# Kernel optimization log

Measured on AMD Instinct MI355X. Metric: run time of the kernel, lower is better.

## Reference

```python
"""Hybrid streaming-encoder layer with parallel head groups (Hymba-style).

Each layer:
  h   = RMSNorm(x)
  P   = h @ w_in   (one combined projection whose columns are partitioned into
        [q | k | v | forget-logits]  for the forgetting-attention group and
        [lru_x | lru_gate]           for the RG-LRU group)
  A   = forgetting attention (FoX): QK-norm softmax attention, frame-causal,
        logits += sum_{s<j<=t} log f_j, f_j = sigmoid(w_f.x_j + b_f), swept in
        128-query blocks against the causal key prefix
  R   = RG-LRU (Griffin): causal depthwise conv (width 4) -> block-diagonal
        gates -> h_t = a_t h_{t-1} + sqrt(1-a_t^2)(i_t x_t) -> * gelu(gate)
  x   = x + concat(RMSNorm(A), RMSNorm(R)) @ w_out
  x   = x + SwiGLU(RMSNorm(x))
Inputs : x (BATCH, SEQ, D_MODEL) float32 plus per-layer parameters stacked on a
         leading DEPTH axis.
Output : (BATCH, SEQ, D_MODEL).
All mixers read only the current and earlier frames, hence are chunk-causal
for chunks of CHUNK frames.
"""
import math
import jax
import jax.numpy as jnp
from jax import lax

D_MODEL = 1024
BATCH = 16
SEQ = 4096
DEPTH = 1

Q_BLOCK = 128
ATT_HEADS = 8
HEAD_DIM = 64
ATT_WIDTH = ATT_HEADS * HEAD_DIM
LRU_WIDTH = D_MODEL - ATT_WIDTH
LRU_BLOCKS = 8
LRU_BLOCK_DIM = LRU_WIDTH // LRU_BLOCKS
CONV_WIDTH = 4
LRU_C = 8.0
D_FF = -(-8 * D_MODEL // (3 * 256)) * 256
IN_WIDTH = 3 * ATT_WIDTH + ATT_HEADS + 2 * LRU_WIDTH
NORM_EPS = 1e-6


def rmsnorm(x, g):
    xf = x.astype(jnp.float32)
    y = xf * lax.rsqrt(jnp.mean(xf * xf, axis=-1, keepdims=True) + NORM_EPS)
    return (y * g.astype(jnp.float32)).astype(x.dtype)


def forgetting_attention(q, k, v, cum_logf):
    """q,k,v: (B,H,S,hd); cum_logf: (B,H,S) float32 inclusive cumsum of log f.
    Frame-causal softmax attention with bias F[t]-F[s]; each 128-query block
    attends only to the key prefix up to its last frame."""
    seq = q.shape[2]
    scale = 1.0 / math.sqrt(HEAD_DIM)
    outs = []
    for start in range(0, seq, Q_BLOCK):
        end = start + Q_BLOCK
        qb = q[:, :, start:end]
        kb = k[:, :, :end]
        vb = v[:, :, :end]
        s = jnp.einsum('bhqd,bhkd->bhqk', qb, kb).astype(jnp.float32) * scale
        s = s + (cum_logf[:, :, start:end, None] - cum_logf[:, :, None, :end])
        mask = jnp.arange(start, end)[:, None] >= jnp.arange(end)[None, :]
        s = jnp.where(mask[None, None], s, -jnp.inf)
        p = jax.nn.softmax(s, axis=-1).astype(vb.dtype)
        outs.append(jnp.einsum('bhqk,bhkd->bhqd', p, vb))
    return jnp.concatenate(outs, axis=2)


def causal_depthwise_conv(x, w, b):
    """x: (B,S,C), w: (CONV_WIDTH,C), b: (C,). Left-padded; w[-1] hits the current frame."""
    seq = x.shape[1]
    xp = jnp.pad(x, ((0, 0), (CONV_WIDTH - 1, 0), (0, 0)))
    y = b
    for j in range(CONV_WIDTH):
        y = y + xp[:, j:j + seq] * w[j]
    return y


def _lin_combine(c1, c2):
    a1, b1 = c1
    a2, b2 = c2
    return a1 * a2, a2 * b1 + b2


def rg_lru(x, w_a, b_a, w_x, b_x, lam):
    """x: (B,S,C). Real-gated linear recurrent unit with block-diagonal gates."""
    bsz, seq, ch = x.shape
    xb = x.reshape(bsz, seq, LRU_BLOCKS, LRU_BLOCK_DIM)
    gate_a = jnp.einsum('bsnd,nde->bsne', xb, w_a).reshape(bsz, seq, ch) + b_a
    gate_x = jnp.einsum('bsnd,nde->bsne', xb, w_x).reshape(bsz, seq, ch) + b_x
    r = jax.nn.sigmoid(gate_a.astype(jnp.float32))
    i = jax.nn.sigmoid(gate_x.astype(jnp.float32))
    log_a = -LRU_C * r * jax.nn.softplus(-lam.astype(jnp.float32))
    a = jnp.exp(log_a)
    u = jnp.sqrt(-jnp.expm1(2.0 * log_a)) * (i * x.astype(jnp.float32))
    _, h = lax.associative_scan(_lin_combine, (a, u), axis=1)
    return h.astype(x.dtype)


def setup_inputs(seed: int = 0) -> dict:
    key = jax.random.key(seed)
    ks = jax.random.split(key, 20)
    f32 = jnp.float32
    nrm = lambda k, shape, s: jax.random.normal(k, shape, f32) * s
    x = jax.random.normal(ks[0], (BATCH, SEQ, D_MODEL), f32)
    norm1_g = 1.0 + nrm(ks[1], (DEPTH, D_MODEL), 0.02)
    w_in = nrm(ks[2], (DEPTH, D_MODEL, IN_WIDTH), D_MODEL ** -0.5)
    q_norm_g = 1.0 + nrm(ks[3], (DEPTH, HEAD_DIM), 0.02)
    k_norm_g = 1.0 + nrm(ks[4], (DEPTH, HEAD_DIM), 0.02)
    b_f = 2.0 + nrm(ks[5], (DEPTH, ATT_HEADS), 0.5)
    conv_w = nrm(ks[6], (DEPTH, CONV_WIDTH, LRU_WIDTH), CONV_WIDTH ** -0.5)
    conv_b = nrm(ks[7], (DEPTH, LRU_WIDTH), 0.01)
    w_a = nrm(ks[8], (DEPTH, LRU_BLOCKS, LRU_BLOCK_DIM, LRU_BLOCK_DIM), LRU_BLOCK_DIM ** -0.5)
    b_a = nrm(ks[9], (DEPTH, LRU_WIDTH), 0.01)
    w_x = nrm(ks[10], (DEPTH, LRU_BLOCKS, LRU_BLOCK_DIM, LRU_BLOCK_DIM), LRU_BLOCK_DIM ** -0.5)
    b_x = nrm(ks[11], (DEPTH, LRU_WIDTH), 0.01)
    ac = jax.random.uniform(ks[12], (DEPTH, LRU_WIDTH), f32, 0.9, 0.999)
    a0 = ac ** (1.0 / LRU_C)
    lam = jnp.log(a0) - jnp.log1p(-a0)
    attn_out_g = 1.0 + nrm(ks[13], (DEPTH, ATT_WIDTH), 0.02)
    lru_out_g = 1.0 + nrm(ks[14], (DEPTH, LRU_WIDTH), 0.02)
    w_out = nrm(ks[15], (DEPTH, D_MODEL, D_MODEL), D_MODEL ** -0.5)
    norm2_g = 1.0 + nrm(ks[16], (DEPTH, D_MODEL), 0.02)
    w_gate = nrm(ks[17], (DEPTH, D_MODEL, D_FF), D_MODEL ** -0.5)
    w_up = nrm(ks[18], (DEPTH, D_MODEL, D_FF), D_MODEL ** -0.5)
    w_down = nrm(ks[19], (DEPTH, D_FF, D_MODEL), D_FF ** -0.5)
    return {"x": x, "norm1_g": norm1_g, "w_in": w_in, "q_norm_g": q_norm_g,
            "k_norm_g": k_norm_g, "b_f": b_f, "conv_w": conv_w, "conv_b": conv_b,
            "w_a": w_a, "b_a": b_a, "w_x": w_x, "b_x": b_x, "lam": lam,
            "attn_out_g": attn_out_g, "lru_out_g": lru_out_g, "w_out": w_out,
            "norm2_g": norm2_g, "w_gate": w_gate, "w_up": w_up, "w_down": w_down}


def reference(x, norm1_g, w_in, q_norm_g, k_norm_g, b_f, conv_w, conv_b, w_a, b_a,
              w_x, b_x, lam, attn_out_g, lru_out_g, w_out, norm2_g, w_gate, w_up,
              w_down):
    bsz, seq, _ = x.shape
    split_at = [ATT_WIDTH, 2 * ATT_WIDTH, 3 * ATT_WIDTH, 3 * ATT_WIDTH + ATT_HEADS,
                3 * ATT_WIDTH + ATT_HEADS + LRU_WIDTH]
    for l in range(DEPTH):
        h = rmsnorm(x, norm1_g[l])
        proj = h @ w_in[l]
        q, k, v, f_logit, lru_x, lru_gate = jnp.split(proj, split_at, axis=-1)

        q = rmsnorm(q.reshape(bsz, seq, ATT_HEADS, HEAD_DIM), q_norm_g[l])
        k = rmsnorm(k.reshape(bsz, seq, ATT_HEADS, HEAD_DIM), k_norm_g[l])
        v = v.reshape(bsz, seq, ATT_HEADS, HEAD_DIM)
        q, k, v = (t.transpose(0, 2, 1, 3) for t in (q, k, v))
        log_f = jax.nn.log_sigmoid(f_logit.astype(jnp.float32) + b_f[l].astype(jnp.float32))
        cum_logf = jnp.cumsum(log_f, axis=1).transpose(0, 2, 1)
        att = forgetting_attention(q, k, v, cum_logf)
        att = att.transpose(0, 2, 1, 3).reshape(bsz, seq, ATT_WIDTH)

        xc = causal_depthwise_conv(lru_x, conv_w[l], conv_b[l])
        hr = rg_lru(xc, w_a[l], b_a[l], w_x[l], b_x[l], lam[l])
        rec = hr * jax.nn.gelu(lru_gate)

        mixed = jnp.concatenate([rmsnorm(att, attn_out_g[l]), rmsnorm(rec, lru_out_g[l])], axis=-1)
        x = x + mixed @ w_out[l]

        h2 = rmsnorm(x, norm2_g[l])
        x = x + (jax.nn.silu(h2 @ w_gate[l]) * (h2 @ w_up[l])) @ w_down[l]
    return x
```

## Files before the change

kernel.hip:

```cpp
#include <hip/hip_runtime.h>
#include <hip/hip_cooperative_groups.h>
#include <cstdio>
#include <cstdint>
namespace cg = cooperative_groups;
namespace pg8 {
#define PG8_LAS __attribute__((address_space(3)))
typedef unsigned short bf16_t;
typedef short bf16x8 __attribute__((ext_vector_type(8)));
typedef float f32x4 __attribute__((ext_vector_type(4)));
typedef unsigned u32x4 __attribute__((ext_vector_type(4)));
constexpr int BM = 256, BK = 64, HALF = 128, HTB = HALF * BK * 2  , STAGE_BYTES = 8 * HTB, NXCD = 8, WGM = 8;

__host__ __device__ __forceinline__ int lds_byte(int r, int c) { const int st = (r >> 4) * 2 + (c >> 5), rr = r & 15, cc = c & 31, ob = rr * 64 + cc * 2; return st * 1024 + (ob ^ (((ob >> 9) & 1) << 5)); }
__host__ __device__ __forceinline__ void stage_rc(int b, int& R, int& C) { const int st = b / 1024, sb = b % 1024, swz = sb ^ (((sb >> 9) & 1) << 5); R = (st >> 1) * 16 + swz / 64; C = (st & 1) * 32 + (swz % 64) / 2; }
__host__ __device__ __forceinline__ int perm32(int rho) { const int n = rho >> 4, i = rho & 15; return 8 * (i >> 2) + 4 * n + (i & 3); }

struct Unit { int pm, pn; };
struct Gemm { const bf16_t* A; const bf16_t* Bt; int M, N, K; };

struct StaticOrder {
    int nM, nN, nwg, G, c;
    __host__ __device__ void init(int M, int N, int G_, int c_) { nM = M / BM; nN = N / BM; nwg = nM * nN; G = G_; c = c_; }
    __host__ __device__ bool next(int i, Unit& u) const {
        const long L = (long)i * G + c; if (L >= nwg) return false;
        int wgid = (int)L; { const int q = nwg / NXCD, r = nwg % NXCD, xcd = wgid % NXCD, off = wgid / NXCD; wgid = (xcd < r ? xcd * (q + 1) : r * (q + 1) + (xcd - r) * q) + off; }
        const int nig = WGM * nN, gid = wgid / nig, fm = gid * WGM, gsz = (nM - fm) < WGM ? (nM - fm) : WGM;
        u.pm = fm + ((wgid % nig) % gsz); u.pn = (wgid % nig) / gsz; return true;
    }
    __device__ __forceinline__ void a_ready(const Unit&) const {}
    __device__ __forceinline__ void done(const Unit&) const {}
};

__device__ __forceinline__ unsigned cvt_pk_bf16(float lo, float hi) { unsigned r; asm volatile("v_cvt_pk_bf16_f32 %0, %1, %2" : "=v"(r) : "v"(lo), "v"(hi)); return r; }
typedef float f32x2 __attribute__((ext_vector_type(2)));
__device__ __forceinline__ float fast_rcp(float x) { return __builtin_amdgcn_rcpf(x); }
__device__ __forceinline__ float fast_exp(float x) { return __builtin_amdgcn_exp2f(x * 1.4426950408889634f); }
template <bool NT = false> __device__ __forceinline__ void stage_rows128(PG8_LAS unsigned char* stg, int fr, int lane, int cA, u32x4 dA, int cB, u32x4 dB, char* g0, size_t pitch) {
    *(PG8_LAS u32x4*)(stg + fr * 128 + ((cA ^ (fr & 7)) << 4)) = dA;
    *(PG8_LAS u32x4*)(stg + fr * 128 + ((cB ^ (fr & 7)) << 4)) = dB;
    const int r = lane >> 3, c = lane & 7;
    const u32x4 v0 = *(const PG8_LAS u32x4*)(stg + r * 128 + ((c ^ r) << 4));
    const u32x4 v1 = *(const PG8_LAS u32x4*)(stg + (r + 8) * 128 + ((c ^ r) << 4));
    if (NT) { __builtin_nontemporal_store(v0, (u32x4*)(g0 + (size_t)r * pitch + c * 16)); __builtin_nontemporal_store(v1, (u32x4*)(g0 + (size_t)(r + 8) * pitch + c * 16)); }
    else { *(u32x4*)(g0 + (size_t)r * pitch + c * 16) = v0; *(u32x4*)(g0 + (size_t)(r + 8) * pitch + c * 16) = v1; }
}
__device__ __forceinline__ void unstage_issue(const char* g0, size_t pitch, int lane, u32x4& v0, u32x4& v1) {
    const int r = lane >> 3, c = lane & 7;
    v0 = __builtin_nontemporal_load((const u32x4*)(g0 + (size_t)r * pitch + c * 16)); v1 = __builtin_nontemporal_load((const u32x4*)(g0 + (size_t)(r + 8) * pitch + c * 16));
}
__device__ __forceinline__ void unstage_take(PG8_LAS unsigned char* stg, int fr, int lane, const u32x4& v0, const u32x4& v1, int cA, u32x4& dA, int cB, u32x4& dB) {
    const int r = lane >> 3, c = lane & 7;
    *(PG8_LAS u32x4*)(stg + r * 128 + ((c ^ r) << 4)) = v0;
    *(PG8_LAS u32x4*)(stg + (r + 8) * 128 + ((c ^ r) << 4)) = v1;
    dA = *(const PG8_LAS u32x4*)(stg + fr * 128 + ((cA ^ (fr & 7)) << 4));
    dB = *(const PG8_LAS u32x4*)(stg + fr * 128 + ((cB ^ (fr & 7)) << 4));
}
__device__ __forceinline__ void stage_rows64(PG8_LAS unsigned char* stg, int fr, int fq, int lane, u32x4 dA, u32x4 dB, char* g0, char* g1, size_t pitch) {
    *(PG8_LAS u32x4*)(stg + fr * 64 + ((fq ^ ((fr >> 1) & 3)) << 4)) = dA;
    *(PG8_LAS u32x4*)(stg + (16 + fr) * 64 + ((fq ^ ((fr >> 1) & 3)) << 4)) = dB;
    const int r = lane >> 2, c = lane & 3;
    const u32x4 v0 = *(const PG8_LAS u32x4*)(stg + r * 64 + ((c ^ ((r >> 1) & 3)) << 4));
    const u32x4 v1 = *(const PG8_LAS u32x4*)(stg + (16 + r) * 64 + ((c ^ ((r >> 1) & 3)) << 4));
    __builtin_nontemporal_store(v0, (u32x4*)(g0 + (size_t)r * pitch + c * 16));
    __builtin_nontemporal_store(v1, (u32x4*)(g1 + (size_t)r * pitch + c * 16));
}
struct EpiProj {
    static constexpr bool PERM = true, AFTER_DRAIN = false;
    bf16_t* base; size_t stride; const float* gq; const float* gk; float qscale; const float* rs1;
    __device__ __forceinline__ void operator()(const f32x4 (&acc)[2][2][4][2], const Unit& u, int wr, int wc, int fr, int fq, PG8_LAS unsigned char* stg, int lane) const {
        const int kind = u.pn >> 1;
        bf16_t* dst = base + (size_t)kind * stride;
        const int rowg = u.pm * BM + wr * 64;
        const int colw = (u.pn & 1) * 256 + 64 * wc;
        float rsv[2][4];
#pragma unroll
        for (int ai = 0; ai < 2; ++ai)
#pragma unroll
            for (int m = 0; m < 4; ++m) rsv[ai][m] = rs1[rowg + ai * HALF + m * 16 + fr];
        if (kind < 2) {
            const float* g = (kind == 0) ? gq : gk; const float sc = (kind == 0) ? qscale : 1.f;
            f32x4 gv[2][2];
#pragma unroll
            for (int bj = 0; bj < 2; ++bj)
#pragma unroll
                for (int n = 0; n < 2; ++n) gv[bj][n] = *(const f32x4*)(g + 32 * bj + 8 * fq + 4 * n) * sc;
#pragma unroll
            for (int ai = 0; ai < 2; ++ai)
#pragma unroll
                for (int m = 0; m < 4; ++m) {
                    float ss = 0.f;
#pragma unroll
                    for (int bj = 0; bj < 2; ++bj)
#pragma unroll
                        for (int n = 0; n < 2; ++n) { const f32x4 x = acc[ai][bj][m][n]; ss += (x[0] * x[0] + x[1] * x[1]) + (x[2] * x[2] + x[3] * x[3]); }
                    ss += __shfl_xor(ss, 16); ss += __shfl_xor(ss, 32);
                    const float r1 = rsv[ai][m], rs = r1 * rsqrtf(r1 * r1 * ss * (1.0f / 64.0f) + 1e-6f);
                    u32x4 w[2];
#pragma unroll
                    for (int bj = 0; bj < 2; ++bj) { const f32x4 v0 = acc[ai][bj][m][0] * rs * gv[bj][0], v1 = acc[ai][bj][m][1] * rs * gv[bj][1];
                        w[bj].x = cvt_pk_bf16(v0[0], v0[1]); w[bj].y = cvt_pk_bf16(v0[2], v0[3]); w[bj].z = cvt_pk_bf16(v1[0], v1[1]); w[bj].w = cvt_pk_bf16(v1[2], v1[3]); }
                    stage_rows128<true>(stg, fr, lane, fq, w[0], 4 + fq, w[1], (char*)(dst + (size_t)(rowg + ai * HALF + m * 16) * 512 + colw), 1024);
                }
        } else {
#pragma unroll
            for (int ai = 0; ai < 2; ++ai)
#pragma unroll
                for (int m = 0; m < 4; ++m) { u32x4 w[2];
#pragma unroll
                    for (int bj = 0; bj < 2; ++bj) { const f32x4 v0 = acc[ai][bj][m][0] * rsv[ai][m], v1 = acc[ai][bj][m][1] * rsv[ai][m];
                        w[bj].x = cvt_pk_bf16(v0[0], v0[1]); w[bj].y = cvt_pk_bf16(v0[2], v0[3]); w[bj].z = cvt_pk_bf16(v1[0], v1[1]); w[bj].w = cvt_pk_bf16(v1[2], v1[3]); }
                    stage_rows128<true>(stg, fr, lane, fq, w[0], 4 + fq, w[1], (char*)(dst + (size_t)(rowg + ai * HALF + m * 16) * 512 + colw), 1024); }
        }
    }
};
struct EpiSwiGLU {
    static constexpr bool PERM = true, AFTER_DRAIN = false;
    bf16_t* O; int ldc; const float* rss;
    __device__ __forceinline__ void operator()(const f32x4 (&acc)[2][2][4][2], const Unit& u, int wr, int wc, int fr, int fq, PG8_LAS unsigned char* stg, int lane) const {
        const int row0 = u.pm * BM + wr * 64 + fr, col0 = u.pn * 128 + wc * 32 + 8 * fq;
        float rsv[2][4];
#pragma unroll
        for (int ai = 0; ai < 2; ++ai)
#pragma unroll
            for (int m = 0; m < 4; ++m) rsv[ai][m] = rsqrtf(rss[row0 + ai * HALF + m * 16] * (1.0f / 1024.0f) + 1e-6f);
#pragma unroll
        for (int ai = 0; ai < 2; ++ai)
#pragma unroll
            for (int mp = 0; mp < 2; ++mp) { u32x4 w[2];
#pragma unroll
                for (int mm = 0; mm < 2; ++mm) { const int m = 2 * mp + mm; f32x4 a[2];
                    const float rs = rsv[ai][m], ce = -1.4426950408889634f * rs, rs2 = rs * rs;
#pragma unroll
                    for (int n = 0; n < 2; ++n) { const f32x4 g = acc[ai][0][m][n], gu = g * acc[ai][1][m][n]; f32x4 e = g * ce;
#pragma unroll
                        for (int i = 0; i < 4; ++i) e[i] = __builtin_amdgcn_exp2f(e[i]);
                        e = e + 1.0f;
#pragma unroll
                        for (int i = 0; i < 4; ++i) e[i] = __builtin_amdgcn_rcpf(e[i]);
                        a[n] = gu * (e * rs2); }
                    w[mm].x = cvt_pk_bf16(a[0][0], a[0][1]); w[mm].y = cvt_pk_bf16(a[0][2], a[0][3]); w[mm].z = cvt_pk_bf16(a[1][0], a[1][1]); w[mm].w = cvt_pk_bf16(a[1][2], a[1][3]); }
                char* g0 = (char*)(O + (size_t)(u.pm * BM + wr * 64 + ai * HALF + 32 * mp) * ldc + u.pn * 128 + wc * 32);
                stage_rows64(stg, fr, fq, lane, w[0], w[1], g0, g0 + (size_t)16 * ldc * 2, (size_t)ldc * 2); }
    }
};
struct EpiResNorm {
    static constexpr bool PERM = true, AFTER_DRAIN = false;
    const bf16_t* base; bf16_t* xb; float* rss; int ldc;
    __device__ __forceinline__ void operator()(const f32x4 (&acc)[2][2][4][2], const Unit& u, int wr, int wc, int fr, int fq, PG8_LAS unsigned char* stg, int lane) const {
        const int rowg = u.pm * BM + wr * 64, colw = u.pn * BM + 64 * wc;
        u32x4 l0[2][4], l1[2][4];
        { const int r = lane >> 3, c = lane & 7; const bf16_t* gp = base + (size_t)rowg * ldc + colw + c * 8;
#pragma unroll
          for (int ai = 0; ai < 2; ++ai)
#pragma unroll
              for (int m = 0; m < 4; ++m) { l0[ai][m] = __builtin_nontemporal_load((const u32x4*)(gp + (size_t)(ai * HALF + m * 16 + r) * ldc)); l1[ai][m] = __builtin_nontemporal_load((const u32x4*)(gp + (size_t)(ai * HALF + m * 16 + r + 8) * ldc)); } }
#pragma unroll
        for (int ai = 0; ai < 2; ++ai)
#pragma unroll
            for (int m = 0; m < 4; ++m) { const int row = rowg + ai * HALF + m * 16 + fr; float ss = 0.f; u32x4 w[2];
                u32x4 rb[2]; unstage_take(stg, fr, lane, l0[ai][m], l1[ai][m], fq, rb[0], 4 + fq, rb[1]);
#pragma unroll
                for (int bj = 0; bj < 2; ++bj) { const u32x4 b = rb[bj]; f32x4 v[2];
                    v[0] = (f32x4){__uint_as_float(b.x << 16), __uint_as_float(b.x & 0xffff0000u), __uint_as_float(b.y << 16), __uint_as_float(b.y & 0xffff0000u)} + acc[ai][bj][m][0];
                    v[1] = (f32x4){__uint_as_float(b.z << 16), __uint_as_float(b.z & 0xffff0000u), __uint_as_float(b.w << 16), __uint_as_float(b.w & 0xffff0000u)} + acc[ai][bj][m][1];
#pragma unroll
                    for (int n = 0; n < 2; ++n) ss += (v[n][0] * v[n][0] + v[n][1] * v[n][1]) + (v[n][2] * v[n][2] + v[n][3] * v[n][3]);
                    w[bj].x = cvt_pk_bf16(v[0][0], v[0][1]); w[bj].y = cvt_pk_bf16(v[0][2], v[0][3]); w[bj].z = cvt_pk_bf16(v[1][0], v[1][1]); w[bj].w = cvt_pk_bf16(v[1][2], v[1][3]); }
                stage_rows128(stg, fr, lane, fq, w[0], 4 + fq, w[1], (char*)(xb + (size_t)(rowg + ai * HALF + m * 16) * ldc + colw), (size_t)ldc * 2);
                ss += __shfl_xor(ss, 16); ss += __shfl_xor(ss, 32);
                if (fq == 0) atomicAdd(rss + row, ss); }
    }
};
struct EpiRes {
    static constexpr bool PERM = true, AFTER_DRAIN = false;
    const bf16_t* base; float* out; int ldc;
    __device__ __forceinline__ void operator()(const f32x4 (&acc)[2][2][4][2], const Unit& u, int wr, int wc, int fr, int fq, PG8_LAS unsigned char* stg, int lane) const {
        u32x4 l0[2][4], l1[2][4];
        { const int r = lane >> 3, c = lane & 7; const bf16_t* gp = base + (size_t)(u.pm * BM + wr * 64) * ldc + u.pn * BM + wc * 32 + (c >> 2) * HALF + (c & 3) * 8;
#pragma unroll
          for (int ai = 0; ai < 2; ++ai)
#pragma unroll
              for (int m = 0; m < 4; ++m) { l0[ai][m] = __builtin_nontemporal_load((const u32x4*)(gp + (size_t)(ai * HALF + m * 16 + r) * ldc)); l1[ai][m] = __builtin_nontemporal_load((const u32x4*)(gp + (size_t)(ai * HALF + m * 16 + r + 8) * ldc)); } }
#pragma unroll
        for (int ai = 0; ai < 2; ++ai)
#pragma unroll
            for (int m = 0; m < 4; ++m) {
                u32x4 rb[2]; unstage_take(stg, fr, lane, l0[ai][m], l1[ai][m], fq, rb[0], 4 + fq, rb[1]);
#pragma unroll
                for (int bj = 0; bj < 2; ++bj) { const u32x4 b = rb[bj];
                    const f32x4 b0 = {__uint_as_float(b.x << 16), __uint_as_float(b.x & 0xffff0000u), __uint_as_float(b.y << 16), __uint_as_float(b.y & 0xffff0000u)};
                    const f32x4 b1 = {__uint_as_float(b.z << 16), __uint_as_float(b.z & 0xffff0000u), __uint_as_float(b.w << 16), __uint_as_float(b.w & 0xffff0000u)};
                    const f32x4 o0 = b0 + acc[ai][bj][m][0], o1 = b1 + acc[ai][bj][m][1];
                    stage_rows128<true>(stg, fr, lane, 2 * fq, __builtin_bit_cast(u32x4, o0), 2 * fq + 1, __builtin_bit_cast(u32x4, o1),
                                  (char*)(out + (size_t)(u.pm * BM + wr * 64 + ai * HALF + m * 16) * ldc + u.pn * BM + bj * HALF + wc * 32), (size_t)ldc * 4); } }
    }
};
template <class Epi, class Sched, bool ALIGN_EPI = false, bool SP2 = false>
__device__ __forceinline__ void gemm_phase(PG8_LAS unsigned char* lds, const Gemm g, const Sched& S, const Epi& E) {
    int tid_ = threadIdx.x; asm volatile("" : "+v"(tid_));
    const int tid = tid_, wid = __builtin_amdgcn_readfirstlane(tid >> 6), lane = tid & 63, wr = wid >> 2, wc = wid & 3, fr = lane & 15, fq = lane >> 4;
    const int K = g.K, nt = K / BK;
    unsigned voffA[2], voffB[2];
#pragma unroll
    for (int i = 0; i < 2; ++i) { int R, C; stage_rc(tid * 16 + i * 8192, R, C); const int Rb = Epi::PERM ? ((R & ~31) + perm32(R & 31)) : R;
        voffA[i] = (unsigned)(R * K + C) * 2u; voffB[i] = (unsigned)(Rb * K + C) * 2u; }
    const size_t kstep = (size_t)(BK * 2);
    const size_t hstep = (size_t)HALF * K * 2;
    const size_t tstep = 2 * hstep;
    const unsigned ldsw = (unsigned)wid * 1024u;
    const int aoff = lds_byte(wr * 64 + fr, fq * 8), boff = lds_byte(wc * 32 + fr, fq * 8);
#define PG8_SA(b, h) (((b) * 2 + (h)) * HTB)
#define PG8_SB(b, h) ((4 + (b) * 2 + (h)) * HTB)
#define PG8_STAGE(bufoff, gbase, voff) do { _Pragma("unroll") for (int _i = 0; _i < 2; ++_i) \
        __builtin_amdgcn_global_load_lds((const unsigned*)((const char*)(gbase) + (voff)[_i]), (PG8_LAS unsigned*)(lds + (bufoff) + ldsw + _i * 8192), 16, 0, 0); } while (0)
#define PG8_LDA(dst, b, h) do { _Pragma("unroll") for (int m = 0; m < 4; ++m) _Pragma("unroll") for (int k = 0; k < 2; ++k) dst[m][k] = *(const PG8_LAS bf16x8*)(lds + PG8_SA(b, h) + aoff + m * 2048 + k * 1024); } while (0)
#define PG8_LDB(dst, b, h) do { _Pragma("unroll") for (int n = 0; n < 2; ++n) _Pragma("unroll") for (int k = 0; k < 2; ++k) dst[n][k] = *(const PG8_LAS bf16x8*)(lds + PG8_SB(b, h) + boff + n * 2048 + k * 1024); } while (0)
#define PG8_MMA(ai, bj, At, Bt) do { __builtin_amdgcn_s_setprio(1); _Pragma("unroll") for (int m = 0; m < 4; ++m) _Pragma("unroll") for (int n = 0; n < 2; ++n) _Pragma("unroll") for (int k = 0; k < 2; ++k) \
        acc[ai][bj][m][n] = __builtin_amdgcn_mfma_f32_16x16x32_bf16(Bt[n][k], At[m][k], acc[ai][bj][m][n], 0, 0, 0); __builtin_amdgcn_s_setprio(0); } while (0)
#define PG8_WAIT_V(n) asm volatile("s_waitcnt vmcnt(" #n ")" ::: "memory")
#define PG8_WAIT_L(n) asm volatile("s_waitcnt lgkmcnt(" #n ")" ::: "memory")
#define PG8_BAR __builtin_amdgcn_s_barrier()
#define PG8_SCHED __builtin_amdgcn_sched_barrier(0)
    Unit cur, nxt; int ui = 0;
    if (!S.next(0, cur)) return;
    f32x4 acc[2][2][4][2];
#pragma unroll
    for (int a = 0; a < 2; ++a)
#pragma unroll
        for (int b = 0; b < 2; ++b)
#pragma unroll
            for (int m = 0; m < 4; ++m)
#pragma unroll
                for (int n = 0; n < 2; ++n) acc[a][b][m][n] = (f32x4){0.f, 0.f, 0.f, 0.f};
    bf16x8 At[4][2], B0[2][2], B1[2][2];
    const char* cA = (const char*)g.A + (size_t)cur.pm * tstep; const char* cB = (const char*)g.Bt + (size_t)cur.pn * tstep;
    S.a_ready(cur);
    if constexpr (SP2) {
        PG8_STAGE(PG8_SB(0, 0), cB, voffB); PG8_STAGE(PG8_SB(0, 1), cB + hstep, voffB); PG8_STAGE(PG8_SA(0, 0), cA, voffA); PG8_STAGE(PG8_SA(0, 1), cA + hstep, voffA);
        if (wr == 1) PG8_BAR;
        PG8_WAIT_V(2); PG8_BAR;
        PG8_STAGE(PG8_SB(1, 0), cB + kstep, voffB); PG8_STAGE(PG8_SA(1, 0), cA + kstep, voffA); PG8_STAGE(PG8_SB(1, 1), cB + hstep + kstep, voffB);
        PG8_WAIT_V(6); PG8_BAR;
    } else {
        PG8_STAGE(PG8_SB(0, 0), cB, voffB); PG8_STAGE(PG8_SA(0, 0), cA, voffA); PG8_STAGE(PG8_SB(0, 1), cB + hstep, voffB); PG8_STAGE(PG8_SA(0, 1), cA + hstep, voffA);
        if (wr == 1) PG8_BAR;
        PG8_WAIT_V(4); PG8_BAR;
        PG8_STAGE(PG8_SB(1, 0), cB + kstep, voffB); PG8_STAGE(PG8_SA(1, 0), cA + kstep, voffA); PG8_STAGE(PG8_SB(1, 1), cB + hstep + kstep, voffB);
        PG8_WAIT_V(6); PG8_BAR;
    }
    for (;;) {
        const bool has_next = S.next(ui + 1, nxt);
        const char* nA = has_next ? (const char*)g.A + (size_t)nxt.pm * tstep : cA; const char* nB = has_next ? (const char*)g.Bt + (size_t)nxt.pn * tstep : cB;
        for (int t = 0; t < nt; t += 2) {
            const bool last = (t == nt - 2);
            const char* a1 = cA + (size_t)(t + 1) * kstep;
            const char* a2 = last ? nA : cA + (size_t)(t + 2) * kstep; const char* b2 = last ? nB : cB + (size_t)(t + 2) * kstep;
            const char* a3 = a2 + kstep; const char* b3 = b2 + kstep;
            if (last && has_next) S.a_ready(nxt);
            if constexpr (SP2) {
            PG8_LDB(B0, 0, 0); PG8_LDB(B1, 0, 1); PG8_SCHED; PG8_LDA(At, 0, 0); PG8_STAGE(PG8_SA(1, 1), a1 + hstep, voffA);
            PG8_WAIT_V(8); PG8_WAIT_L(0); PG8_BAR; PG8_MMA(0, 0, At, B0); PG8_MMA(0, 1, At, B1); PG8_BAR; PG8_SCHED;
            PG8_LDA(At, 0, 1); PG8_STAGE(PG8_SB(0, 0), b2, voffB); PG8_STAGE(PG8_SB(0, 1), b2 + hstep, voffB); PG8_STAGE(PG8_SA(0, 0), a2, voffA);
            PG8_WAIT_V(8); PG8_WAIT_L(0); PG8_BAR; PG8_MMA(1, 0, At, B0); PG8_MMA(1, 1, At, B1); PG8_BAR; PG8_SCHED;
            PG8_LDB(B0, 1, 0); PG8_LDB(B1, 1, 1); PG8_SCHED; PG8_LDA(At, 1, 0); PG8_STAGE(PG8_SA(0, 1), a2 + hstep, voffA);
            PG8_WAIT_V(8); PG8_WAIT_L(0); PG8_BAR; PG8_MMA(0, 0, At, B0); PG8_MMA(0, 1, At, B1); PG8_BAR; PG8_SCHED;
            PG8_LDA(At, 1, 1); PG8_STAGE(PG8_SB(1, 0), b3, voffB); PG8_STAGE(PG8_SB(1, 1), b3 + hstep, voffB); PG8_STAGE(PG8_SA(1, 0), a3, voffA);
            PG8_WAIT_V(8); PG8_WAIT_L(0); PG8_BAR; PG8_MMA(1, 0, At, B0); PG8_MMA(1, 1, At, B1); PG8_BAR; PG8_SCHED;
            } else {
            PG8_LDB(B0, 0, 0); PG8_SCHED; PG8_LDA(At, 0, 0); PG8_STAGE(PG8_SA(1, 1), a1 + hstep, voffA);
            PG8_WAIT_L(8); PG8_BAR; PG8_WAIT_L(0); PG8_MMA(0, 0, At, B0); PG8_BAR; PG8_SCHED;
            PG8_LDB(B1, 0, 1); PG8_STAGE(PG8_SB(0, 0), b2, voffB);
            PG8_BAR; PG8_WAIT_L(0); PG8_MMA(0, 1, At, B1); PG8_BAR;
            PG8_LDA(At, 0, 1); PG8_STAGE(PG8_SA(0, 0), a2, voffA);
            PG8_BAR; PG8_WAIT_L(0); PG8_MMA(1, 0, At, B0); PG8_BAR; PG8_SCHED;
            PG8_STAGE(PG8_SB(0, 1), b2 + hstep, voffB);
            PG8_WAIT_V(6); PG8_BAR; PG8_MMA(1, 1, At, B1); PG8_BAR;
            PG8_LDB(B0, 1, 0); PG8_SCHED; PG8_LDA(At, 1, 0); PG8_STAGE(PG8_SA(0, 1), a2 + hstep, voffA);
            PG8_WAIT_L(8); PG8_BAR; PG8_WAIT_L(0); PG8_MMA(0, 0, At, B0); PG8_BAR; PG8_SCHED;
            PG8_LDB(B1, 1, 1); PG8_STAGE(PG8_SB(1, 0), b3, voffB);
            PG8_BAR; PG8_WAIT_L(0); PG8_MMA(0, 1, At, B1); PG8_BAR;
            PG8_LDA(At, 1, 1); PG8_STAGE(PG8_SA(1, 0), a3, voffA);
            PG8_BAR; PG8_WAIT_L(0); PG8_MMA(1, 0, At, B0); PG8_BAR; PG8_SCHED;
            PG8_STAGE(PG8_SB(1, 1), b3 + hstep, voffB);
            PG8_WAIT_V(6); PG8_BAR; PG8_MMA(1, 1, At, B1); PG8_BAR;
            }
        }
        if constexpr (ALIGN_EPI) { if (wr == 0) PG8_BAR; }
        if constexpr (!Epi::AFTER_DRAIN) { E(acc, cur, wr, wc, fr, fq, lds + STAGE_BYTES + wid * 2048, lane); S.done(cur); }
        if (!has_next) break;
#pragma unroll
        for (int a = 0; a < 2; ++a)
#pragma unroll
            for (int b = 0; b < 2; ++b)
#pragma unroll
                for (int m = 0; m < 4; ++m)
#pragma unroll
                    for (int n = 0; n < 2; ++n) acc[a][b][m][n] = (f32x4){0.f, 0.f, 0.f, 0.f};
        cur = nxt; cA = nA; cB = nB; ++ui;
        if constexpr (ALIGN_EPI) { if (wr == 1) PG8_BAR; }
    }
    PG8_WAIT_V(0);
    if constexpr (!ALIGN_EPI) { if (wr == 0) PG8_BAR; }
    PG8_BAR;
    if constexpr (Epi::AFTER_DRAIN) { E.fused(acc, cur, wr, wc, fr, fq, lds, wid, lane); S.done(cur); }
#undef PG8_SA
#undef PG8_SB
#undef PG8_STAGE
#undef PG8_LDA
#undef PG8_LDB
#undef PG8_MMA
#undef PG8_WAIT_V
#undef PG8_WAIT_L
#undef PG8_BAR
#undef PG8_SCHED
}
}
constexpr int BATCH = 16, SEQ = 4096, DM = 1024, NH = 8, HD = 64, AW = 512, LW = 512, DFF = 2816, INW = 2568;
constexpr int M = BATCH * SEQ;
constexpr int NPROJ = 2560;
constexpr float NORM_EPS = 1e-6f, LOG2E = 1.4426950408889634f;
constexpr float QSCALE = 0.125f * 1.4426950408889634f;
constexpr int NWAVES = 8, NTHREADS = 512;
constexpr int LT = 64, NLT = SEQ / LT;

constexpr size_t MiB = 1u << 20;
constexpr size_t WS_W1 = 0;
constexpr size_t WS_WO = 6 * MiB;
constexpr size_t WS_WGU = 8 * MiB;
constexpr size_t WS_WD = 20 * MiB;
constexpr size_t WS_WG = 26 * MiB;
constexpr size_t WS_LOGF = 27 * MiB;
constexpr size_t WS_F = 29 * MiB;
constexpr size_t WS_AGGA = 31 * MiB, WS_AGGH = 33 * MiB;
constexpr size_t WS_HA = 36 * MiB;
constexpr size_t WS_Q = 164 * MiB;
constexpr size_t SZ_T = 64 * MiB;
constexpr size_t WS_ATT = WS_Q + 5 * SZ_T, WS_HL = WS_Q + 6 * SZ_T, WS_AC = WS_Q + 7 * SZ_T;
constexpr size_t WS_XB = WS_Q;
constexpr size_t WS_ACT = WS_Q + 2 * SZ_T;
constexpr size_t WS_BAR = 35 * MiB + 512 * 1024;
constexpr size_t WS_RSS = 35 * MiB;
constexpr size_t WS_MX = WS_Q + 8 * SZ_T;
constexpr size_t WS_END = WS_MX + 128 * MiB;
constexpr size_t WS_RS1 = 35 * MiB + 640 * 1024;
static_assert(WS_ACT + (size_t)M * DFF * 2 <= WS_END, "act overlay");

#define LAS __attribute__((address_space(3)))
typedef unsigned short bf16;
typedef unsigned u32x4 __attribute__((ext_vector_type(4)));
typedef unsigned u32x2 __attribute__((ext_vector_type(2)));
typedef float f32x4 __attribute__((ext_vector_type(4)));
typedef float f32x16 __attribute__((ext_vector_type(16)));
typedef short bf16x8 __attribute__((ext_vector_type(8)));
typedef short s16x4 __attribute__((ext_vector_type(4)));
__device__ __forceinline__ unsigned pk2(float lo, float hi) { return pg8::cvt_pk_bf16(lo, hi); }
__device__ __forceinline__ float bflo(unsigned w) { return __uint_as_float(w << 16); }
__device__ __forceinline__ float bfhi(unsigned w) { return __uint_as_float(w & 0xffff0000u); }
__device__ __forceinline__ float ex2(float x) { return __builtin_amdgcn_exp2f(x); }
__device__ __forceinline__ float wave_sum(float v) {
#pragma unroll
    for (int o = 1; o < 64; o <<= 1) v += __shfl_xor(v, o);
    return v;
}
__device__ __forceinline__ float sigmoidf_(float z) { return __builtin_amdgcn_rcpf(1.f + ex2(-z * LOG2E)); }

__device__ __forceinline__ void transpose_item(const float* src, int ldw, bf16* dst  , int K, LAS float* scr, int lane, const float* ksc = nullptr  ) {
    if ((ldw & 3) == 0 && (((size_t)src) & 15) == 0) {
        f32x4 v[8];
#pragma unroll
        for (int i = 0; i < 8; ++i) v[i] = *(const f32x4*)(src + (size_t)(8 * i + (lane >> 3)) * ldw + 4 * (lane & 7));
#pragma unroll
        for (int i = 0; i < 8; ++i) { const int kk = 8 * i + (lane >> 3); const float sc = ksc ? ksc[kk] : 1.f;
#pragma unroll
            for (int q = 0; q < 4; ++q) scr[kk * 33 + 4 * (lane & 7) + q] = v[i][q] * sc; }
    } else {
#pragma unroll 8
        for (int i = 0; i < 32; ++i) { const int kk = 2 * i + (lane >> 5); float v = src[(size_t)kk * ldw + (lane & 31)]; if (ksc) v *= ksc[kk]; scr[kk * 33 + (lane & 31)] = v; }
    }
    asm volatile("s_waitcnt lgkmcnt(0)" ::: "memory");
    const int c = lane & 7;
#pragma unroll
    for (int j = 0; j < 4; ++j) { const int n = (lane >> 3) + 8 * j; const LAS float* s = scr + (8 * c) * 33 + n;
        u32x4 o; o.x = pk2(s[0 * 33], s[1 * 33]); o.y = pk2(s[2 * 33], s[3 * 33]); o.z = pk2(s[4 * 33], s[5 * 33]); o.w = pk2(s[6 * 33], s[7 * 33]);
        *(u32x4*)(dst + (size_t)n * K + 8 * c) = o; }
    asm volatile("s_waitcnt lgkmcnt(0)" ::: "memory");
}

struct Params {
    const float* x; const float* norm1_g; const float* w_in; const float* q_g; const float* k_g; const float* b_f; const float* conv_w; const float* conv_b;
    const float* w_a; const float* b_a; const float* w_x; const float* b_x; const float* lam; const float* att_g; const float* lru_g; const float* w_out;
    const float* norm2_g; const float* w_gate; const float* w_up; const float* w_down;
    float* out; unsigned char* ws;
};

__device__ __forceinline__ void p0_weights(const Params& P, LAS unsigned char* lds, int gw, int ngw, int wave, int lane) {
    LAS float* scr = (LAS float*)(lds + wave * 8704);
    bf16* W1 = (bf16*)(P.ws + WS_W1); bf16* WO = (bf16*)(P.ws + WS_WO); bf16* WGU = (bf16*)(P.ws + WS_WGU); bf16* WD = (bf16*)(P.ws + WS_WD); bf16* WG = (bf16*)(P.ws + WS_WG);
    constexpr int I1 = 16 * (NPROJ / 32), I2 = 16 * (DM / 32), I3 = 16 * (2 * DFF / 32), I4 = (DFF / 64) * (DM / 32), I5 = 32;
    for (int it = gw; it < I1 + I2 + I3 + I4 + I5; it += ngw) {
        int r = it;
        if (r < I1) { const int nb = r % (NPROJ / 32), kb = r / (NPROJ / 32), n0 = nb * 32;
            const int pn = n0 >> 8, p = n0 & 255, bj = p >> 7, wc = (p >> 5) & 3; const int L = 256 * pn + 64 * wc + 32 * bj; const int sc = (L < 1536) ? L : L + 8;
            transpose_item(P.w_in + (size_t)(64 * kb) * INW + sc, INW, W1 + (size_t)n0 * DM + 64 * kb, DM, scr, lane, P.norm1_g + 64 * kb); continue; }
        r -= I1;
        if (r < I2) { const int nb = r % (DM / 32), kb = r / (DM / 32), n0 = nb * 32;
            const int pn = n0 >> 8, p = n0 & 255, bj = p >> 7, wc = (p >> 5) & 3; const int L = 256 * pn + 64 * wc + 32 * bj;
            transpose_item(P.w_out + (size_t)(64 * kb) * DM + L, DM, WO + (size_t)n0 * DM + 64 * kb, DM, scr, lane); continue; }
        r -= I2;
        if (r < I3) { const int nb = r % (2 * DFF / 32), kb = r / (2 * DFF / 32), n0 = nb * 32; const int pn = n0 >> 8, p = n0 & 255;
            const float* src = (p < 128) ? (P.w_gate + 128 * pn + p) : (P.w_up + 128 * pn + p - 128);
            transpose_item(src + (size_t)(64 * kb) * DFF, DFF, WGU + (size_t)n0 * DM + 64 * kb, DM, scr, lane, P.norm2_g + 64 * kb); continue; }
        r -= I3;
        if (r < I4) { const int nb = r % (DM / 32), kb = r / (DM / 32);
            transpose_item(P.w_down + (size_t)(64 * kb) * DM + 32 * nb, DM, WD + (size_t)(32 * nb) * DFF + 64 * kb, DFF, scr, lane); continue; }
        r -= I4;
        { const int gn = r >> 1, nb = r & 1; const float* src = ((gn < 8) ? P.w_a : P.w_x) + (size_t)(gn & 7) * 4096 + 32 * nb;
            transpose_item(src, 64, WG + (size_t)gn * 4096 + (size_t)(32 * nb) * 64, 64, scr, lane); }
    }
}

__device__ __forceinline__ void row_pass(const float* src, const float* g, bf16* dst, float* rs1, const float* w_in, const float* b_f, float* logf, int gw, int ngw, int lane) {
    f32x4 wf[4][4][2];
#pragma unroll
    for (int j = 0; j < 4; ++j) { const f32x4 gv = *(const f32x4*)(g + 4 * lane + 256 * j);
#pragma unroll
        for (int i = 0; i < 4; ++i) { const float* wp = w_in + (size_t)(256 * j + 4 * lane + i) * INW + 1536; wf[j][i][0] = *(const f32x4*)wp * gv[i]; wf[j][i][1] = *(const f32x4*)(wp + 4) * gv[i]; } }
    f32x4 nv[4];
    if (gw < M) {
#pragma unroll
        for (int j = 0; j < 4; ++j) nv[j] = __builtin_nontemporal_load((const f32x4*)(src + (size_t)gw * DM) + lane + 64 * j);
    }
    for (int m = gw; m < M; m += ngw) {
        f32x4 v[4]; float s = 0.f;
#pragma unroll
        for (int j = 0; j < 4; ++j) v[j] = nv[j];
        if (m + ngw < M) {
#pragma unroll
            for (int j = 0; j < 4; ++j) nv[j] = __builtin_nontemporal_load((const f32x4*)(src + (size_t)(m + ngw) * DM) + lane + 64 * j);
        }
        unsigned long long* o8 = (unsigned long long*)(dst + (size_t)m * DM) + lane;
#pragma unroll
        for (int j = 0; j < 4; ++j) o8[64 * j] = (unsigned long long)pk2(v[j][0], v[j][1]) | ((unsigned long long)pk2(v[j][2], v[j][3]) << 32);
#pragma unroll
        for (int j = 0; j < 4; ++j) s += (v[j][0] * v[j][0] + v[j][1] * v[j][1]) + (v[j][2] * v[j][2] + v[j][3] * v[j][3]);
        f32x4 a0 = {0.f, 0.f, 0.f, 0.f}, a1 = {0.f, 0.f, 0.f, 0.f};
#pragma unroll
        for (int j = 0; j < 4; ++j)
#pragma unroll
            for (int i = 0; i < 4; ++i) { a0 += wf[j][i][0] * v[j][i]; a1 += wf[j][i][1] * v[j][i]; }
        const float rs = rsqrtf(wave_sum(s) * (1.f / DM) + NORM_EPS);
        float z[8];
#pragma unroll
        for (int hh = 0; hh < 4; ++hh) { z[hh] = wave_sum(a0[hh]); z[4 + hh] = wave_sum(a1[hh]); }
        float zz = z[0];
#pragma unroll
        for (int hh = 1; hh < 8; ++hh) zz = (lane == hh) ? z[hh] : zz;
        if (lane < 8) { zz = zz * rs + b_f[lane]; const float lf = fminf(zz, 0.f) - log1pf(expf(-fabsf(zz)));
            const int b = m / SEQ, s_ = m % SEQ; logf[((size_t)(b * NH + lane)) * SEQ + s_] = lf; }
        if (lane == 8) rs1[m] = rs;
    }
}

__device__ __forceinline__ void cumsum_seq(const float* logf, float* F, int seq, int lane) {
    const f32x4* src = (const f32x4*)(logf + (size_t)seq * SEQ + 64 * lane);
    f32x4 v[16]; float s = 0.f;
#pragma unroll
    for (int i = 0; i < 16; ++i) { v[i] = src[i]; s += (v[i][0] + v[i][1]) + (v[i][2] + v[i][3]); }
    float inc = s;
#pragma unroll
    for (int o = 1; o < 64; o <<= 1) { const float t = __shfl_up(inc, o); if (lane >= o) inc += t; }
    float run = inc - s;
    f32x4* dst = (f32x4*)(F + (size_t)seq * SEQ + 64 * lane);
#pragma unroll
    for (int i = 0; i < 16; ++i) { f32x4 o; run += v[i][0]; o[0] = run; run += v[i][1]; o[1] = run; run += v[i][2]; o[2] = run; run += v[i][3]; o[3] = run; dst[i] = o; }
}

__device__ __forceinline__ void lru_unit(const Params& P, int b, int c, LAS unsigned char* lds, int wave, int lane) {
    const int fr = lane & 15, fq = lane >> 4;
    const bf16* LX = (const bf16*)(P.ws + WS_Q + 3 * SZ_T);
    const bf16* WG = (const bf16*)(P.ws + WS_WG);
    unsigned* HLAC = (unsigned*)(P.ws + WS_HL);
    LAS unsigned char* stg = lds + wave * (64 * 272);
    float* AGGA = (float*)(P.ws + WS_AGGA); float* AGGH = (float*)(P.ws + WS_AGGH);
    const size_t rowbase = (size_t)b * SEQ; const int tb = c * LT;
    float ba[4], bx[4], c8[4];
#pragma unroll
    for (int nn = 0; nn < 4; ++nn) { const int e = 64 * wave + 16 * nn + fr; ba[nn] = P.b_a[e]; bx[nn] = P.b_x[e]; c8[nn] = P.lam[e]; }
    bf16x8 wan[2], wxn[2];
#pragma unroll
    for (int kk = 0; kk < 2; ++kk) { wan[kk] = *(const bf16x8*)(WG + ((size_t)(wave) * 64 + fr) * 64 + 32 * kk + 8 * fq); wxn[kk] = *(const bf16x8*)(WG + ((size_t)(8 + wave) * 64 + fr) * 64 + 32 * kk + 8 * fq); }
    {
        u32x4 lr[9];
#pragma unroll
        for (int i = 0; i < 9; ++i) { const int row = 8 * i + (lane >> 3); const int tt = tb + row - 3; lr[i] = (u32x4){0u, 0u, 0u, 0u};
            if (row < 67 && tt >= 0) lr[i] = __builtin_nontemporal_load((const u32x4*)(LX + (rowbase + tt) * LW + 64 * wave + 8 * (lane & 7))); }
#pragma unroll
        for (int i = 0; i < 9; ++i) { const int row = 8 * i + (lane >> 3); *(LAS u32x4*)(stg + row * 144 + (lane & 7) * 16) = lr[i]; }
    }
    bf16x8 xa[4][2];
#pragma unroll
    for (int kk = 0; kk < 2; ++kk) {
        const int ch0 = 64 * wave + 32 * kk + 8 * fq;
        f32x4 cw[4][2], cb[2];
#pragma unroll
        for (int j = 0; j < 4; ++j) { cw[j][0] = *(const f32x4*)(P.conv_w + j * LW + ch0); cw[j][1] = *(const f32x4*)(P.conv_w + j * LW + ch0 + 4); }
        cb[0] = *(const f32x4*)(P.conv_b + ch0); cb[1] = *(const f32x4*)(P.conv_b + ch0 + 4);
#pragma unroll
        for (int m = 0; m < 4; ++m) {
            const int tl = 16 * (fr >> 2) + 4 * m + (fr & 3);
            u32x4 w[4];
#pragma unroll
            for (int j = 0; j < 4; ++j) w[j] = *(const LAS u32x4*)(stg + (tl + j) * 144 + (32 * kk + 8 * fq) * 2);
            f32x4 a0 = cb[0], a1 = cb[1];
#pragma unroll
            for (int j = 0; j < 4; ++j) {
                a0[0] += bflo(w[j].x) * cw[j][0][0]; a0[1] += bfhi(w[j].x) * cw[j][0][1]; a0[2] += bflo(w[j].y) * cw[j][0][2]; a0[3] += bfhi(w[j].y) * cw[j][0][3];
                a1[0] += bflo(w[j].z) * cw[j][1][0]; a1[1] += bfhi(w[j].z) * cw[j][1][1]; a1[2] += bflo(w[j].w) * cw[j][1][2]; a1[3] += bfhi(w[j].w) * cw[j][1][3]; }
            u32x4 pk; pk.x = pk2(a0[0], a0[1]); pk.y = pk2(a0[2], a0[3]); pk.z = pk2(a1[0], a1[1]); pk.w = pk2(a1[2], a1[3]);
            xa[m][kk] = __builtin_bit_cast(bf16x8, pk);
        }
    }
#pragma unroll
    for (int nn = 0; nn < 4; ++nn) c8[nn] = 8.f * (fmaxf(-c8[nn], 0.f) + log1pf(expf(-fabsf(c8[nn]))));
#pragma unroll
    for (int nn = 0; nn < 4; ++nn) {
        asm volatile("" ::: "memory");
        const int e = 64 * wave + 16 * nn + fr;
        bf16x8 wa[2], wx[2];
#pragma unroll
        for (int kk = 0; kk < 2; ++kk) { wa[kk] = wan[kk]; wx[kk] = wxn[kk]; }
        if (nn < 3) {
#pragma unroll
            for (int kk = 0; kk < 2; ++kk) { wan[kk] = *(const bf16x8*)(WG + ((size_t)(wave) * 64 + 16 * (nn + 1) + fr) * 64 + 32 * kk + 8 * fq); wxn[kk] = *(const bf16x8*)(WG + ((size_t)(8 + wave) * 64 + 16 * (nn + 1) + fr) * 64 + 32 * kk + 8 * fq); }
        }
        bf16x8 idm[2];
#pragma unroll
        for (int kk = 0; kk < 2; ++kk) {
            const int idx = 16 * nn + fr - 32 * kk - 8 * fq;
            bf16x8 t;
#pragma unroll
            for (int i = 0; i < 8; ++i) t[i] = (idx == i) ? (short)0x3F80 : (short)0;
            idm[kk] = t;
        }
        float hl[16], al[16]; float H = 0.f, A = 1.f;
#pragma unroll
        for (int m = 0; m < 4; ++m) {
            f32x4 ga = {0.f, 0.f, 0.f, 0.f}, gx = ga, xc = ga;
#pragma unroll
            for (int kk = 0; kk < 2; ++kk) {
                ga = __builtin_amdgcn_mfma_f32_16x16x32_bf16(xa[m][kk], wa[kk], ga, 0, 0, 0);
                gx = __builtin_amdgcn_mfma_f32_16x16x32_bf16(xa[m][kk], wx[kk], gx, 0, 0, 0);
                xc = __builtin_amdgcn_mfma_f32_16x16x32_bf16(xa[m][kk], idm[kk], xc, 0, 0, 0);
            }
#pragma unroll
            for (int jj = 0; jj < 4; ++jj) {
                const float r = sigmoidf_(ga[jj] + ba[nn]), ig = sigmoidf_(gx[jj] + bx[nn]);
                const float la = -c8[nn] * r;
                const float a = ex2(la * LOG2E);
                const float t2 = 2.f * la;
                const float om = (t2 > -0.004f) ? -t2 * (1.f + 0.5f * t2) : (1.f - a * a);
                const float uu = __builtin_amdgcn_sqrtf(om) * (ig * xc[jj]);
                A *= a; H = a * H + uu; hl[4 * m + jj] = H; al[4 * m + jj] = A;
            }
        }
        float Ai = A, Hi = H;
        { const float Ap = __shfl_up(Ai, 16), Hp = __shfl_up(Hi, 16); if (fq >= 1) { Hi = Ai * Hp + Hi; Ai = Ai * Ap; } }
        { const float Ap = __shfl_up(Ai, 32), Hp = __shfl_up(Hi, 32); if (fq >= 2) { Hi = Ai * Hp + Hi; Ai = Ai * Ap; } }
        float Pin = __shfl_up(Ai, 16), Hin = __shfl_up(Hi, 16); if (fq == 0) { Pin = 1.f; Hin = 0.f; }
#pragma unroll
        for (int k = 0; k < 16; ++k) {
            const float hv = hl[k] + al[k] * Hin, av = al[k] * Pin;
            *(LAS unsigned*)(stg + (16 * fq + k) * 272 + (16 * nn + fr) * 4) = pk2(hv, av);
        }
        if (fq == 3) { const size_t ao = ((size_t)b * NLT + c) * LW + e; AGGA[ao] = Ai; AGGH[ao] = Hi; }
    }
#pragma unroll 4
    for (int k = 0; k < 16; ++k) { const int row = 4 * k + (lane >> 4), ch = lane & 15;
        const u32x4 w = *(const LAS u32x4*)(stg + row * 272 + ch * 16);
        __builtin_nontemporal_store(w, (u32x4*)(HLAC + (rowbase + tb + row) * LW + 64 * wave + 4 * ch)); }
}

namespace att {
constexpr int KST = 144, VST = 192, KB = 64 * KST, VB = 64 * VST, BUF = KB + VB + 256;
constexpr int OST = 2 * BUF, OSTW = 32 * 144;
typedef short v4i16_t __attribute__((ext_vector_type(4)));
__device__ __forceinline__ s16x4 vtr(const LAS unsigned char* p) { return __builtin_bit_cast(s16x4, __builtin_amdgcn_ds_read_tr16_b64_v4i16((LAS v4i16_t*)p)); }
__device__ __forceinline__ float max3f(float a, float b, float c) { float r; asm("v_max3_f32 %0, %1, %2, %3" : "=v"(r) : "v"(a), "v"(b), "v"(c)); return r; }
struct TileRegs { u32x4 k, v; float f; };
struct UnitPre { bf16x8 qf[4]; float Fref, Fend; TileRegs t; };
__device__ __forceinline__ void unit_of(int i, int G, int& b, int& h, int& qb) { const int rest = i >> 4, r = i & 15; qb = ((i / G) & 1) ? r : 15 - r; b = rest & 15; h = rest >> 4; }
__device__ __forceinline__ TileRegs load_tile(const bf16* kg, const bf16* vg, const float* F, int j, int tid) {
    TileRegs t; t.k = *(const u32x4*)(kg + (size_t)(64 * j) * AW); t.v = *(const u32x4*)(vg + (size_t)(64 * j) * AW); t.f = 0.f; if (tid < 64) t.f = F[64 * j + tid]; return t; }
__device__ __forceinline__ void store_tile(LAS unsigned char* bb, const TileRegs& t, float Fref, int krow, int kch, int tid) {
    *(LAS u32x4*)(bb + krow * KST + kch * 16) = t.k; *(LAS u32x4*)(bb + KB + krow * VST + kch * 16) = t.v; if (tid < 64) ((LAS float*)(bb + KB + VB))[tid] = (Fref - t.f) * LOG2E; }
__device__ __forceinline__ UnitPre prefetch_unit(const Params& P, int b, int h, int qb, int tid, int wave, int lane) {
    UnitPre u; const int r32 = lane & 31, hi = lane >> 5, t0 = qb * 256, NT = (t0 + 256) / 64; const size_t rowbase = (size_t)b * SEQ;
    const bf16* Q = (const bf16*)(P.ws + WS_Q); const bf16* K = (const bf16*)(P.ws + WS_Q + SZ_T); const bf16* V = (const bf16*)(P.ws + WS_Q + 2 * SZ_T);
    const float* F = (const float*)(P.ws + WS_F) + ((size_t)b * NH + h) * SEQ;
    const bf16* qp = Q + (rowbase + t0 + 32 * wave + r32) * AW + h * HD + 8 * hi;
#pragma unroll
    for (int ds = 0; ds < 4; ++ds) u.qf[ds] = __builtin_nontemporal_load((const bf16x8*)(qp + 16 * ds));
    u.Fref = F[t0]; const int jl = (lane < NT) ? lane : (NT - 1); u.Fend = F[64 * jl + 63];
    const int krow = tid >> 3, kch = tid & 7;
    u.t = load_tile(K + (rowbase + krow) * AW + h * HD + kch * 8, V + (rowbase + krow) * AW + h * HD + kch * 8, F, NT - 1, tid);
    return u;
}
__device__ __forceinline__ void attn_phase(const Params& P, LAS unsigned char* lds, int bx, int G, int tid, int wave, int lane, float skip_thr) {
    const int r32 = lane & 31, hi = lane >> 5, krow = tid >> 3, kch = tid & 7;
    const int NU = BATCH * NH * 16;
    const int pr = (r32 & ~12) | ((r32 & 4) << 1) | ((r32 & 8) >> 1);
    const int koff = pr * KST + 16 * hi;
    const int voff = (8 * hi + ((lane & 15) >> 2)) * VST + (16 * ((lane >> 4) & 1) + 4 * (lane & 3)) * 2;
    if (bx >= NU) return;
    int b, h, qb; unit_of(bx, G, b, h, qb);
    UnitPre pre = prefetch_unit(P, b, h, qb, tid, wave, lane);
    for (int i = bx; i < NU; i += G) {
        const bf16* K = (const bf16*)(P.ws + WS_Q + SZ_T); const bf16* V = (const bf16*)(P.ws + WS_Q + 2 * SZ_T);
        bf16* O = (bf16*)(P.ws + WS_ATT); const float* F = (const float*)(P.ws + WS_F) + ((size_t)b * NH + h) * SEQ;
        const size_t rowbase = (size_t)b * SEQ; const int t0 = qb * 256;
        const int qpos = t0 + 32 * wave + r32;
        const int NT = (t0 + 256) / 64;
        bf16x8 qf[4];
#pragma unroll
        for (int ds = 0; ds < 4; ++ds) qf[ds] = pre.qf[ds];
        const float Fref = pre.Fref;
        int j0;
        {
            const float bl = (Fref - pre.Fend) * LOG2E;
            const unsigned long long mk = __ballot((lane < NT) && (bl >= skip_thr));
            j0 = mk ? (int)__builtin_ctzll(mk) : (NT - 1);
            j0 = __builtin_amdgcn_readfirstlane(j0);
            if (j0 > NT - 4) j0 = NT - 4;
        }
        const bf16* kg = K + (rowbase + krow) * AW + h * HD + kch * 8;
        const bf16* vg = V + (rowbase + krow) * AW + h * HD + kch * 8;
        store_tile(lds, pre.t, Fref, krow, kch, tid);
        TileRegs n1 = load_tile(kg, vg, F, NT - 2, tid);
        __syncthreads();
        int nb = b, nh = h, nqb = qb;
        if (i + G < NU) { unit_of(i + G, G, nb, nh, nqb); pre = prefetch_unit(P, nb, nh, nqb, tid, wave, lane); }
        f32x16 o0 = {}, o1 = {}; float mrun = -1e30f, lrun = 0.f;
        for (int j = NT - 1; j >= j0; --j) {
            const int cur = (NT - 1 - j) & 1;
            TileRegs n2 = n1;
            if (j - 2 >= j0) n2 = load_tile(kg, vg, F, j - 2, tid);
            if (64 * j <= t0 + 32 * wave) {
                const LAS unsigned char* bb = lds + cur * BUF;
                const LAS float* Bl = (const LAS float*)(bb + KB + VB);
                f32x16 p0, p1;
#pragma unroll
                for (int g = 0; g < 4; ++g) { const f32x4 t = *(const LAS f32x4*)(Bl + 8 * hi + 16 * (g >> 1) + 4 * (g & 1)); const f32x4 u = *(const LAS f32x4*)(Bl + 32 + 8 * hi + 16 * (g >> 1) + 4 * (g & 1));
#pragma unroll
                    for (int q = 0; q < 4; ++q) { p0[4 * g + q] = t[q]; p1[4 * g + q] = u[q]; } }
#pragma unroll
                for (int ds = 0; ds < 4; ++ds) {
                    const bf16x8 k0 = *(const LAS bf16x8*)(bb + koff + 32 * ds), k1 = *(const LAS bf16x8*)(bb + koff + 32 * KST + 32 * ds);
                    p0 = __builtin_amdgcn_mfma_f32_32x32x16_bf16(k0, qf[ds], p0, 0, 0, 0);
                    p1 = __builtin_amdgcn_mfma_f32_32x32x16_bf16(k1, qf[ds], p1, 0, 0, 0);
                }
                if (64 * j + 63 > t0 + 32 * wave) {
                    const int kq = qpos - 64 * j;
#pragma unroll
                    for (int jj = 0; jj < 16; ++jj) { const int kl = 8 * hi + (jj & 7) + 16 * (jj >> 3); if (kl > kq) p0[jj] = -INFINITY; if (kl + 32 > kq) p1[jj] = -INFINITY; }
                }
                float ma = max3f(p0[0], p0[1], p1[0]), mb = max3f(p0[2], p0[3], p1[1]); ma = max3f(ma, p1[2], p1[3]);
#pragma unroll
                for (int jj = 4; jj < 16; jj += 4) { ma = max3f(ma, p0[jj], p0[jj + 1]); mb = max3f(mb, p0[jj + 2], p0[jj + 3]); ma = max3f(ma, p1[jj], p1[jj + 1]); mb = max3f(mb, p1[jj + 2], p1[jj + 3]); }
                float mx = max3f(ma, mb, mb);
                mx = max3f(mx, __shfl_xor(mx, 32), mx);
                if (__any(mx > mrun + 8.f)) {
                    const float mnew = max3f(mrun, mx, mx), alpha = ex2(mrun - mnew);
                    mrun = mnew; lrun *= alpha;
#pragma unroll
                    for (int jj = 0; jj < 16; ++jj) { o0[jj] *= alpha; o1[jj] *= alpha; }
                }
                p0 = p0 - mrun; p1 = p1 - mrun;
#pragma unroll
                for (int jj = 0; jj < 16; ++jj) { p0[jj] = ex2(p0[jj]); p1[jj] = ex2(p1[jj]); }
                { const f32x16 sv = p0 + p1; const f32x4 s4 = (f32x4){sv[0], sv[1], sv[2], sv[3]} + (f32x4){sv[4], sv[5], sv[6], sv[7]} + (f32x4){sv[8], sv[9], sv[10], sv[11]} + (f32x4){sv[12], sv[13], sv[14], sv[15]};
                  lrun += (s4[0] + s4[1]) + (s4[2] + s4[3]); }
                bf16x8 pb[4];
#pragma unroll
                for (int c = 0; c < 4; ++c) { u32x4 w;
                    if (c < 2) { w.x = pk2(p0[8 * c], p0[8 * c + 1]); w.y = pk2(p0[8 * c + 2], p0[8 * c + 3]); w.z = pk2(p0[8 * c + 4], p0[8 * c + 5]); w.w = pk2(p0[8 * c + 6], p0[8 * c + 7]); }
                    else { const int c2 = c - 2; w.x = pk2(p1[8 * c2], p1[8 * c2 + 1]); w.y = pk2(p1[8 * c2 + 2], p1[8 * c2 + 3]); w.z = pk2(p1[8 * c2 + 4], p1[8 * c2 + 5]); w.w = pk2(p1[8 * c2 + 6], p1[8 * c2 + 7]); }
                    pb[c] = __builtin_bit_cast(bf16x8, w); }
                const LAS unsigned char* vb = bb + KB + voff;
#pragma unroll
                for (int c = 0; c < 4; ++c) {
                    const s16x4 a0 = vtr(vb + (16 * c) * VST), a1 = vtr(vb + (16 * c + 4) * VST);
                    const s16x4 b0 = vtr(vb + (16 * c) * VST + 64), b1 = vtr(vb + (16 * c + 4) * VST + 64);
                    const bf16x8 va = {a0[0], a0[1], a0[2], a0[3], a1[0], a1[1], a1[2], a1[3]};
                    const bf16x8 vb2 = {b0[0], b0[1], b0[2], b0[3], b1[0], b1[1], b1[2], b1[3]};
                    o0 = __builtin_amdgcn_mfma_f32_32x32x16_bf16(va, pb[c], o0, 0, 0, 0);
                    o1 = __builtin_amdgcn_mfma_f32_32x32x16_bf16(vb2, pb[c], o1, 0, 0, 0);
                }
            }
            if (j > j0) store_tile(lds + (cur ^ 1) * BUF, n1, Fref, krow, kch, tid);
            n1 = n2;
            __syncthreads();
        }
        const float lt = lrun + __shfl_xor(lrun, 32);
        const float inv = 1.f / lt;
        LAS unsigned char* stg = lds + OST + wave * OSTW;
#pragma unroll
        for (int g = 0; g < 4; ++g) {
            u32x2 w0, w1;
            w0.x = pk2(o0[4 * g] * inv, o0[4 * g + 1] * inv); w0.y = pk2(o0[4 * g + 2] * inv, o0[4 * g + 3] * inv);
            w1.x = pk2(o1[4 * g] * inv, o1[4 * g + 1] * inv); w1.y = pk2(o1[4 * g + 2] * inv, o1[4 * g + 3] * inv);
            *(LAS u32x2*)(stg + r32 * 144 + (8 * g + 4 * hi) * 2) = w0; *(LAS u32x2*)(stg + r32 * 144 + (32 + 8 * g + 4 * hi) * 2) = w1;
        }
        bf16* ow = O + (rowbase + t0 + 32 * wave) * AW + h * HD;
#pragma unroll
        for (int q = 0; q < 4; ++q) { const int row = 8 * q + (lane >> 3), ch = lane & 7;
            const u32x4 v = *(const LAS u32x4*)(stg + row * 144 + ch * 16);
            __builtin_nontemporal_store(v, (u32x4*)(ow + (size_t)row * AW + ch * 8)); }
        b = nb; h = nh; qb = nqb;
    }
}
}

__device__ __forceinline__ void mix_superunit(const Params& P, int su, LAS unsigned char* lds, int tid, int wave, int lane) {
    const int b = su >> 4, c0 = 4 * (su & 15);
    const bf16* ATT = (const bf16*)(P.ws + WS_ATT); const unsigned* HLAC = (const unsigned*)(P.ws + WS_HL);
    const bf16* LG = (const bf16*)(P.ws + WS_Q + 4 * SZ_T); bf16* MX = (bf16*)(P.ws + WS_MX);
    const float* AGGA = (const float*)(P.ws + WS_AGGA) + (size_t)b * NLT * LW + tid; const float* AGGH = (const float*)(P.ws + WS_AGGH) + (size_t)b * NLT * LW + tid;
    LAS float* carr = (LAS float*)lds;
    float carry = 0.f;
    {
        int c = 0;
        for (; c + 8 <= c0; c += 8) { float a[8], h[8];
#pragma unroll
            for (int i = 0; i < 8; ++i) { a[i] = AGGA[(c + i) * LW]; h[i] = AGGH[(c + i) * LW]; }
#pragma unroll
            for (int i = 0; i < 8; ++i) carry = h[i] + a[i] * carry; }
        if (c < c0) { float a[4], h[4];
#pragma unroll
            for (int i = 0; i < 4; ++i) { a[i] = AGGA[(c + i) * LW]; h[i] = AGGH[(c + i) * LW]; }
#pragma unroll
            for (int i = 0; i < 4; ++i) carry = h[i] + a[i] * carry; }
    }
    f32x4 ga[2], gr[2];
    ga[0] = *(const f32x4*)(P.att_g + 8 * lane); ga[1] = *(const f32x4*)(P.att_g + 8 * lane + 4);
    gr[0] = *(const f32x4*)(P.lru_g + 8 * lane); gr[1] = *(const f32x4*)(P.lru_g + 8 * lane + 4);
    for (int cc = 0; cc < 4; ++cc) {
        const int c = c0 + cc;
        const float nA = AGGA[c * LW], nH = AGGH[c * LW];
        carr[tid] = carry; __syncthreads();
        const f32x4 cr0 = *(const LAS f32x4*)(carr + 8 * lane), cr1 = *(const LAS f32x4*)(carr + 8 * lane + 4);
        const float crv[8] = {cr0[0], cr0[1], cr0[2], cr0[3], cr1[0], cr1[1], cr1[2], cr1[3]};
#pragma unroll 1
        for (int rg = 0; rg < 2; ++rg) {
            u32x4 wa[4], wg[4], wp[4][2];
#pragma unroll
            for (int r = 0; r < 4; ++r) { const size_t row = (size_t)b * SEQ + c * LT + 8 * wave + 4 * rg + r;
                wa[r] = __builtin_nontemporal_load((const u32x4*)(ATT + row * AW + 8 * lane)); wg[r] = __builtin_nontemporal_load((const u32x4*)(LG + row * LW + 8 * lane));
                wp[r][0] = __builtin_nontemporal_load((const u32x4*)(HLAC + row * LW + 8 * lane)); wp[r][1] = __builtin_nontemporal_load((const u32x4*)(HLAC + row * LW + 8 * lane + 4)); }
#pragma unroll
            for (int r = 0; r < 4; ++r) { const size_t row = (size_t)b * SEQ + c * LT + 8 * wave + 4 * rg + r;
                float av[8], rv[8];
#pragma unroll
                for (int i = 0; i < 4; ++i) { av[2 * i] = bflo(wa[r][i]); av[2 * i + 1] = bfhi(wa[r][i]);
                    const unsigned p0 = wp[r][i >> 1][2 * (i & 1)], p1 = wp[r][i >> 1][2 * (i & 1) + 1];
                    const float h0 = bflo(p0) + bfhi(p0) * crv[2 * i], h1 = bflo(p1) + bfhi(p1) * crv[2 * i + 1];
                    const float g0 = bflo(wg[r][i]), g1 = bfhi(wg[r][i]);
                    const float y0 = 0.7978845608f * (g0 + 0.044715f * g0 * g0 * g0), y1 = 0.7978845608f * (g1 + 0.044715f * g1 * g1 * g1);
                    rv[2 * i] = h0 * g0 * sigmoidf_(2.f * y0); rv[2 * i + 1] = h1 * g1 * sigmoidf_(2.f * y1); }
                float sa = 0.f, sr = 0.f;
#pragma unroll
                for (int i = 0; i < 8; ++i) { sa += av[i] * av[i]; sr += rv[i] * rv[i]; }
                sa = wave_sum(sa); sr = wave_sum(sr);
                const float ra = rsqrtf(sa * (1.f / AW) + NORM_EPS), rr = rsqrtf(sr * (1.f / LW) + NORM_EPS);
                u32x4 oa, orr;
                oa.x = pk2(av[0] * ra * ga[0][0], av[1] * ra * ga[0][1]); oa.y = pk2(av[2] * ra * ga[0][2], av[3] * ra * ga[0][3]);
                oa.z = pk2(av[4] * ra * ga[1][0], av[5] * ra * ga[1][1]); oa.w = pk2(av[6] * ra * ga[1][2], av[7] * ra * ga[1][3]);
                orr.x = pk2(rv[0] * rr * gr[0][0], rv[1] * rr * gr[0][1]); orr.y = pk2(rv[2] * rr * gr[0][2], rv[3] * rr * gr[0][3]);
                orr.z = pk2(rv[4] * rr * gr[1][0], rv[5] * rr * gr[1][1]); orr.w = pk2(rv[6] * rr * gr[1][2], rv[7] * rr * gr[1][3]);
                *(u32x4*)(MX + row * DM + 8 * lane) = oa; *(u32x4*)(MX + row * DM + AW + 8 * lane) = orr;
            }
        }
        carry = nH + nA * carry;
        __syncthreads();
    }
}

#define XB_TMO      128
#define XB_XCNT(j)  (256  + 64 * (j))
#define XB_XSUB(j)  (1280 + 64 * (j))
#define XB_XGEN(j)  (2304 + 64 * (j))
#define XB_TOP      3328
#define XB_TOPGEN   3392
#define XCD_BAR_WORDS 3456
#define XB_SPIN_CAP (1u << 18)

__device__ __forceinline__ unsigned xb_ld(unsigned* p)              { return __hip_atomic_load(p, __ATOMIC_RELAXED, __HIP_MEMORY_SCOPE_AGENT); }
__device__ __forceinline__ unsigned xb_add(unsigned* p, unsigned v) { return __hip_atomic_fetch_add(p, v, __ATOMIC_RELAXED, __HIP_MEMORY_SCOPE_AGENT); }
__device__ __forceinline__ unsigned xb_xcc_id() { return (unsigned)__builtin_amdgcn_s_getreg((3 << 11) | 20) & 0xFu; }
#define XB_SPIN(cond, bar) do { unsigned _sp = 0; while (cond) { __builtin_amdgcn_s_sleep(1); \
    if ((++_sp & 255u) == 0u) { if (xb_ld(&(bar)[XB_TMO])) break; if (_sp > XB_SPIN_CAP) { atomicAdd(&(bar)[XB_TMO], 1u); break; } } } } while (0)

struct XcdBarrier {
    unsigned* bar; unsigned x;
    volatile LAS unsigned* st;
};

__device__ __forceinline__ XcdBarrier xcd_barrier_post(unsigned* bar, volatile LAS unsigned* st) {
    XcdBarrier b; b.bar = bar; b.x = xb_xcc_id(); b.st = st;
    if (threadIdx.x == 0) (void)xb_add(&bar[XB_XCNT(b.x)], 1u);
    return b;
}
__device__ __forceinline__ void xcd_barrier_complete(unsigned* bar, unsigned x, unsigned& nloc, unsigned& nx) {
    const unsigned G = gridDim.x * gridDim.y * gridDim.z;
    unsigned sum, cnt, mine, sp = 0u;
    for (;;) {
        sum = 0u; cnt = 0u; mine = 0u;
#pragma unroll
        for (unsigned j = 0; j < 16; ++j) { const unsigned c = xb_ld(&bar[XB_XCNT(j)]); sum += c; cnt += (c > 0u) ? 1u : 0u; mine = (j == x) ? c : mine; }
        if (sum == G) break;
        __builtin_amdgcn_s_sleep(1);
        if ((++sp & 255u) == 0u) { if (xb_ld(&bar[XB_TMO])) break; if (sp > XB_SPIN_CAP) { atomicAdd(&bar[XB_TMO], 1u); break; } }
    }
    nloc = mine > 0u ? mine : 1u; nx = cnt > 0u ? cnt : 1u;
}

__device__ __forceinline__ void xcd_barrier(const XcdBarrier& b) {
    asm volatile("s_waitcnt vmcnt(0)" ::: "memory");
    __syncthreads();
    if (threadIdx.x == 0) {
        unsigned* bar = b.bar;
        __builtin_amdgcn_s_waitcnt(0);
        unsigned nloc = b.st[0], nx = b.st[1];
        if (nloc == 0u) { xcd_barrier_complete(bar, b.x, nloc, nx); b.st[0] = nloc; b.st[1] = nx; }
        const unsigned old = xb_add(&bar[XB_XSUB(b.x)], 1u);
        const unsigned gen = old / nloc;
        if (old + 1u == (gen + 1u) * nloc) {
            __builtin_amdgcn_fence(__ATOMIC_RELEASE, "agent");
            asm volatile("s_waitcnt vmcnt(0)" ::: "memory");
            const unsigned og = xb_add(&bar[XB_TOP], 1u);
            const unsigned tg = og / nx;
            if (og + 1u == (tg + 1u) * nx) xb_add(&bar[XB_TOPGEN], 1u);
            else XB_SPIN(xb_ld(&bar[XB_TOPGEN]) == tg, bar);
            __builtin_amdgcn_fence(__ATOMIC_ACQUIRE, "agent");
            xb_add(&bar[XB_XGEN(b.x)], 1u);
            asm volatile("s_waitcnt vmcnt(0)" ::: "memory");
        } else {
            XB_SPIN(xb_ld(&bar[XB_XGEN(b.x)]) == gen, bar);
            __builtin_amdgcn_fence(__ATOMIC_ACQUIRE, "agent");
            asm volatile("s_waitcnt vmcnt(0)" ::: "memory");
        }
    }
    __syncthreads();
}

#ifndef REP_P0
#define REP_P0 1
#endif
#ifndef REP_LRU
#define REP_LRU 1
#endif
#ifndef REP_ATT
#define REP_ATT 1
#endif
#ifndef REP_MIX
#define REP_MIX 1
#endif
#ifndef REP_G4
#define REP_G4 1
#endif
constexpr int LDS_BARST = 147456;
constexpr int LDS_BYTES = 147456 + 256;
__global__ void __launch_bounds__(NTHREADS) hymba_fwd(Params P) {
    extern __shared__ __attribute__((aligned(16))) unsigned char lds_raw[];
    LAS unsigned char* lds = (LAS unsigned char*)lds_raw;
    cg::grid_group grid = cg::this_grid();
    const int tid = threadIdx.x, lane = tid & 63, wave = __builtin_amdgcn_readfirstlane(tid >> 6);
    const int G = gridDim.x, bx = blockIdx.x;
    const int gw = bx * NWAVES + wave, ngw = G * NWAVES;
    bf16* HA = (bf16*)(P.ws + WS_HA);
    volatile LAS unsigned* barst = (volatile LAS unsigned*)(lds + LDS_BARST);
    if (tid < 2) barst[tid] = 0u;
    if (bx == 0) for (int i = tid; i < XCD_BAR_WORDS; i += NTHREADS) ((unsigned*)(P.ws + WS_BAR))[i] = 0u;
    __syncthreads();
    grid.sync();
    const XcdBarrier xbar = xcd_barrier_post((unsigned*)(P.ws + WS_BAR), barst);

    p0_weights(P, lds, gw, ngw, wave, lane);
    for (int i = bx * NTHREADS + tid; i < M; i += G * NTHREADS) ((float*)(P.ws + WS_RSS))[i] = 0.f;
    for (int rep = 0; rep < REP_P0; ++rep) row_pass(P.x, P.norm1_g, HA, (float*)(P.ws + WS_RS1), P.w_in, P.b_f, (float*)(P.ws + WS_LOGF), gw, ngw, lane);
    xcd_barrier(xbar);

    if (wave == 0) for (int s = bx; s < BATCH * NH; s += G) cumsum_seq((const float*)(P.ws + WS_LOGF), (float*)(P.ws + WS_F), s, lane);
    {
        pg8::Gemm g{HA, (const pg8::bf16_t*)(P.ws + WS_W1), M, NPROJ, DM}; pg8::StaticOrder S; S.init(M, NPROJ, G, bx);
        pg8::EpiProj E{(pg8::bf16_t*)(P.ws + WS_Q), SZ_T / 2, P.q_g, P.k_g, QSCALE, (const float*)(P.ws + WS_RS1)};
        pg8::gemm_phase<pg8::EpiProj, pg8::StaticOrder, true, true>(lds, g, S, E);
    }
    xcd_barrier(xbar);

    for (int rep = 0; rep < REP_LRU; ++rep) for (int u = bx; u < BATCH * NLT; u += G) lru_unit(P, u / NLT, u % NLT, lds, wave, lane);
    __syncthreads();
    {
        float gqm = 0.f, gkm = 0.f;
        gqm = fabsf(P.q_g[lane]); gkm = fabsf(P.k_g[lane]);
#pragma unroll
        for (int o = 1; o < 64; o <<= 1) { gqm = fmaxf(gqm, __shfl_xor(gqm, o)); gkm = fmaxf(gkm, __shfl_xor(gkm, o)); }
        const float skip_thr = -(2.f * 1.05f * 8.f * gqm * gkm * LOG2E + 40.f);
        for (int rep = 0; rep < REP_ATT; ++rep) att::attn_phase(P, lds, bx, G, tid, wave, lane, skip_thr);
    }
    xcd_barrier(xbar);

    for (int rep = 0; rep < REP_MIX; ++rep) for (int su = bx; su < BATCH * 16; su += G) mix_superunit(P, su, lds, tid, wave, lane);
    xcd_barrier(xbar);

    {
        pg8::Gemm g{(const pg8::bf16_t*)(P.ws + WS_MX), (const pg8::bf16_t*)(P.ws + WS_WO), M, DM, DM}; pg8::StaticOrder S; S.init(M, DM, G, bx);
        pg8::EpiResNorm E{(const pg8::bf16_t*)HA, (pg8::bf16_t*)(P.ws + WS_XB), (float*)(P.ws + WS_RSS), DM};
        pg8::gemm_phase<pg8::EpiResNorm, pg8::StaticOrder, true, true>(lds, g, S, E);
    }
    xcd_barrier(xbar);

    {
        pg8::Gemm g{(const pg8::bf16_t*)(P.ws + WS_XB), (const pg8::bf16_t*)(P.ws + WS_WGU), M, 2 * DFF, DM}; pg8::StaticOrder S; S.init(M, 2 * DFF, G, bx);
        pg8::EpiSwiGLU E{(pg8::bf16_t*)(P.ws + WS_ACT), DFF, (const float*)(P.ws + WS_RSS)};
        for (int rep = 0; rep < REP_G4; ++rep) pg8::gemm_phase<pg8::EpiSwiGLU, pg8::StaticOrder, true, true>(lds, g, S, E);
    }
    xcd_barrier(xbar);

    {
        pg8::Gemm g{(const pg8::bf16_t*)(P.ws + WS_ACT), (const pg8::bf16_t*)(P.ws + WS_WD), M, DM, DFF}; pg8::StaticOrder S; S.init(M, DM, G, bx);
        pg8::EpiRes E{(const pg8::bf16_t*)(P.ws + WS_XB), P.out, DM};
        pg8::gemm_phase<pg8::EpiRes, pg8::StaticOrder, true, true>(lds, g, S, E);
    }
}

extern "C" void kernel_launch(void* const* d_in, const int* in_sizes, int n_in, void* d_out, int out_size, void* d_ws, size_t ws_size, hipStream_t stream) {
    static int grid = 0;
    if (grid == 0) {
        if (n_in != 20 || in_sizes[0] != M * DM || out_size != M * DM || ws_size < WS_END) { fprintf(stderr, "kernel_launch: unexpected shapes (n_in %d, ws %zu)\n", n_in, ws_size); grid = -1; return; }
        int dev = 0, cus = 0, per_cu = 0;
        (void)hipGetDevice(&dev); (void)hipDeviceGetAttribute(&cus, hipDeviceAttributeMultiprocessorCount, dev);
        (void)hipFuncSetAttribute((const void*)hymba_fwd, hipFuncAttributeMaxDynamicSharedMemorySize, LDS_BYTES);
        if (hipOccupancyMaxActiveBlocksPerMultiprocessor(&per_cu, (const void*)hymba_fwd, NTHREADS, LDS_BYTES) != hipSuccess || per_cu < 1) { fprintf(stderr, "kernel_launch: occupancy query failed (%d)\n", per_cu); grid = -1; return; }
        grid = cus * per_cu;
    }
    if (grid < 0) return;
    Params p{};
    const float** pp = (const float**)&p;
    for (int i = 0; i < 20; ++i) pp[i] = (const float*)d_in[i];
    p.out = (float*)d_out; p.ws = (unsigned char*)d_ws;
    void* args[] = {&p};
    hipError_t e = hipLaunchCooperativeKernel((const void*)hymba_fwd, dim3(grid), dim3(NTHREADS), args, LDS_BYTES, stream);
    if (e != hipSuccess) fprintf(stderr, "cooperative launch failed: %s (grid %d)\n", hipGetErrorString(e), grid);
}
```

Before: 1.768 ms.

## Apply RMSNorm in row pass, read fp32 residual, process two query tiles per wave

The row pass now normalizes and applies the gain before the bf16 store, so the projection epilogue no longer needs per-row scales and the gain is dropped from the W_in transpose. The residual epilogue reads the original fp32 x instead of the bf16 normalized copy, and the mix output reuses the HA buffer to shrink the workspace. Attention is restructured so each wave handles two 32-query groups (half as many units), with softmax and masking factored into helpers and an explicit nop for MFMA hazards. bf16 packing now uses a compiler convert builtin. Together these change numerics slightly and alter attention scheduling, raising register pressure.

New measurement: 1.752 ms (median of 2 runs). About the same (-0.9%).

```diff
diff --git a/kernel.hip b/kernel.hip
--- a/kernel.hip
+++ b/kernel.hip
@@ -66,17 +66,12 @@
 }
 struct EpiProj {
     static constexpr bool PERM = true, AFTER_DRAIN = false;
-    bf16_t* base; size_t stride; const float* gq; const float* gk; float qscale; const float* rs1;
+    bf16_t* base; size_t stride; const float* gq; const float* gk; float qscale;
     __device__ __forceinline__ void operator()(const f32x4 (&acc)[2][2][4][2], const Unit& u, int wr, int wc, int fr, int fq, PG8_LAS unsigned char* stg, int lane) const {
         const int kind = u.pn >> 1;
         bf16_t* dst = base + (size_t)kind * stride;
         const int rowg = u.pm * BM + wr * 64;
         const int colw = (u.pn & 1) * 256 + 64 * wc;
-        float rsv[2][4];
-#pragma unroll
-        for (int ai = 0; ai < 2; ++ai)
-#pragma unroll
-            for (int m = 0; m < 4; ++m) rsv[ai][m] = rs1[rowg + ai * HALF + m * 16 + fr];
         if (kind < 2) {
             const float* g = (kind == 0) ? gq : gk; const float sc = (kind == 0) ? qscale : 1.f;
             f32x4 gv[2][2];
@@ -94,7 +89,7 @@
 #pragma unroll
                         for (int n = 0; n < 2; ++n) { const f32x4 x = acc[ai][bj][m][n]; ss += (x[0] * x[0] + x[1] * x[1]) + (x[2] * x[2] + x[3] * x[3]); }
                     ss += __shfl_xor(ss, 16); ss += __shfl_xor(ss, 32);
-                    const float r1 = rsv[ai][m], rs = r1 * rsqrtf(r1 * r1 * ss * (1.0f / 64.0f) + 1e-6f);
+                    const float rs = rsqrtf(ss * (1.0f / 64.0f) + 1e-6f);
                     u32x4 w[2];
 #pragma unroll
                     for (int bj = 0; bj < 2; ++bj) { const f32x4 v0 = acc[ai][bj][m][0] * rs * gv[bj][0], v1 = acc[ai][bj][m][1] * rs * gv[bj][1];
@@ -107,7 +102,7 @@
 #pragma unroll
                 for (int m = 0; m < 4; ++m) { u32x4 w[2];
 #pragma unroll
-                    for (int bj = 0; bj < 2; ++bj) { const f32x4 v0 = acc[ai][bj][m][0] * rsv[ai][m], v1 = acc[ai][bj][m][1] * rsv[ai][m];
+                    for (int bj = 0; bj < 2; ++bj) { const f32x4 v0 = acc[ai][bj][m][0], v1 = acc[ai][bj][m][1];
                         w[bj].x = cvt_pk_bf16(v0[0], v0[1]); w[bj].y = cvt_pk_bf16(v0[2], v0[3]); w[bj].z = cvt_pk_bf16(v1[0], v1[1]); w[bj].w = cvt_pk_bf16(v1[2], v1[3]); }
                     stage_rows128<true>(stg, fr, lane, fq, w[0], 4 + fq, w[1], (char*)(dst + (size_t)(rowg + ai * HALF + m * 16) * 512 + colw), 1024); }
         }
@@ -145,30 +140,30 @@
 };
 struct EpiResNorm {
     static constexpr bool PERM = true, AFTER_DRAIN = false;
-    const bf16_t* base; bf16_t* xb; float* rss; int ldc;
+    const float* base; bf16_t* xb; float* rss; int ldc;
     __device__ __forceinline__ void operator()(const f32x4 (&acc)[2][2][4][2], const Unit& u, int wr, int wc, int fr, int fq, PG8_LAS unsigned char* stg, int lane) const {
         const int rowg = u.pm * BM + wr * 64, colw = u.pn * BM + 64 * wc;
-        u32x4 l0[2][4], l1[2][4];
-        { const int r = lane >> 3, c = lane & 7; const bf16_t* gp = base + (size_t)rowg * ldc + colw + c * 8;
-#pragma unroll
-          for (int ai = 0; ai < 2; ++ai)
-#pragma unroll
-              for (int m = 0; m < 4; ++m) { l0[ai][m] = __builtin_nontemporal_load((const u32x4*)(gp + (size_t)(ai * HALF + m * 16 + r) * ldc)); l1[ai][m] = __builtin_nontemporal_load((const u32x4*)(gp + (size_t)(ai * HALF + m * 16 + r + 8) * ldc)); } }
 #pragma unroll
         for (int ai = 0; ai < 2; ++ai)
 #pragma unroll
-            for (int m = 0; m < 4; ++m) { const int row = rowg + ai * HALF + m * 16 + fr; float ss = 0.f; u32x4 w[2];
-                u32x4 rb[2]; unstage_take(stg, fr, lane, l0[ai][m], l1[ai][m], fq, rb[0], 4 + fq, rb[1]);
-#pragma unroll
-                for (int bj = 0; bj < 2; ++bj) { const u32x4 b = rb[bj]; f32x4 v[2];
-                    v[0] = (f32x4){__uint_as_float(b.x << 16), __uint_as_float(b.x & 0xffff0000u), __uint_as_float(b.y << 16), __uint_as_float(b.y & 0xffff0000u)} + acc[ai][bj][m][0];
-                    v[1] = (f32x4){__uint_as_float(b.z << 16), __uint_as_float(b.z & 0xffff0000u), __uint_as_float(b.w << 16), __uint_as_float(b.w & 0xffff0000u)} + acc[ai][bj][m][1];
-#pragma unroll
-                    for (int n = 0; n < 2; ++n) ss += (v[n][0] * v[n][0] + v[n][1] * v[n][1]) + (v[n][2] * v[n][2] + v[n][3] * v[n][3]);
-                    w[bj].x = cvt_pk_bf16(v[0][0], v[0][1]); w[bj].y = cvt_pk_bf16(v[0][2], v[0][3]); w[bj].z = cvt_pk_bf16(v[1][0], v[1][1]); w[bj].w = cvt_pk_bf16(v[1][2], v[1][3]); }
-                stage_rows128(stg, fr, lane, fq, w[0], 4 + fq, w[1], (char*)(xb + (size_t)(rowg + ai * HALF + m * 16) * ldc + colw), (size_t)ldc * 2);
-                ss += __shfl_xor(ss, 16); ss += __shfl_xor(ss, 32);
-                if (fq == 0) atomicAdd(rss + row, ss); }
+            for (int mp = 0; mp < 2; ++mp) {
+                u32x4 ld[2][2][2];
+#pragma unroll
+                for (int mm = 0; mm < 2; ++mm)
+#pragma unroll
+                    for (int bj = 0; bj < 2; ++bj) unstage_issue((const char*)(base + (size_t)(rowg + ai * HALF + (2 * mp + mm) * 16) * ldc + colw + 32 * bj), (size_t)ldc * 4, lane, ld[mm][bj][0], ld[mm][bj][1]);
+#pragma unroll
+                for (int mm = 0; mm < 2; ++mm) { const int m = 2 * mp + mm; const int row = rowg + ai * HALF + m * 16 + fr; float ss = 0.f; u32x4 w[2];
+#pragma unroll
+                    for (int bj = 0; bj < 2; ++bj) { u32x4 xa, xb2; unstage_take(stg, fr, lane, ld[mm][bj][0], ld[mm][bj][1], 2 * fq, xa, 2 * fq + 1, xb2);
+                        f32x4 v[2]; v[0] = __builtin_bit_cast(f32x4, xa) + acc[ai][bj][m][0]; v[1] = __builtin_bit_cast(f32x4, xb2) + acc[ai][bj][m][1];
+#pragma unroll
+                        for (int n = 0; n < 2; ++n) ss += (v[n][0] * v[n][0] + v[n][1] * v[n][1]) + (v[n][2] * v[n][2] + v[n][3] * v[n][3]);
+                        w[bj].x = cvt_pk_bf16(v[0][0], v[0][1]); w[bj].y = cvt_pk_bf16(v[0][2], v[0][3]); w[bj].z = cvt_pk_bf16(v[1][0], v[1][1]); w[bj].w = cvt_pk_bf16(v[1][2], v[1][3]); }
+                    stage_rows128(stg, fr, lane, fq, w[0], 4 + fq, w[1], (char*)(xb + (size_t)(rowg + ai * HALF + m * 16) * ldc + colw), (size_t)ldc * 2);
+                    ss += __shfl_xor(ss, 16); ss += __shfl_xor(ss, 32);
+                    if (fq == 0) atomicAdd(rss + row, ss); }
+                asm volatile("" ::: "memory"); }
     }
 };
 struct EpiRes {
@@ -340,9 +335,7 @@
 constexpr size_t WS_ACT = WS_Q + 2 * SZ_T;
 constexpr size_t WS_BAR = 35 * MiB + 512 * 1024;
 constexpr size_t WS_RSS = 35 * MiB;
-constexpr size_t WS_MX = WS_Q + 8 * SZ_T;
-constexpr size_t WS_END = WS_MX + 128 * MiB;
-constexpr size_t WS_RS1 = 35 * MiB + 640 * 1024;
+constexpr size_t WS_END = WS_Q + 8 * SZ_T;
 static_assert(WS_ACT + (size_t)M * DFF * 2 <= WS_END, "act overlay");
 
 #define LAS __attribute__((address_space(3)))
@@ -353,7 +346,8 @@
 typedef float f32x16 __attribute__((ext_vector_type(16)));
 typedef short bf16x8 __attribute__((ext_vector_type(8)));
 typedef short s16x4 __attribute__((ext_vector_type(4)));
-__device__ __forceinline__ unsigned pk2(float lo, float hi) { return pg8::cvt_pk_bf16(lo, hi); }
+typedef float f32x2_t __attribute__((ext_vector_type(2))); typedef __bf16 bf16x2_t __attribute__((ext_vector_type(2)));
+__device__ __forceinline__ unsigned pk2(float lo, float hi) { const f32x2_t v = {lo, hi}; return __builtin_bit_cast(unsigned, __builtin_convertvector(v, bf16x2_t)); }
 __device__ __forceinline__ float bflo(unsigned w) { return __uint_as_float(w << 16); }
 __device__ __forceinline__ float bfhi(unsigned w) { return __uint_as_float(w & 0xffff0000u); }
 __device__ __forceinline__ float ex2(float x) { return __builtin_amdgcn_exp2f(x); }
@@ -401,7 +395,7 @@
         int r = it;
         if (r < I1) { const int nb = r % (NPROJ / 32), kb = r / (NPROJ / 32), n0 = nb * 32;
             const int pn = n0 >> 8, p = n0 & 255, bj = p >> 7, wc = (p >> 5) & 3; const int L = 256 * pn + 64 * wc + 32 * bj; const int sc = (L < 1536) ? L : L + 8;
-            transpose_item(P.w_in + (size_t)(64 * kb) * INW + sc, INW, W1 + (size_t)n0 * DM + 64 * kb, DM, scr, lane, P.norm1_g + 64 * kb); continue; }
+            transpose_item(P.w_in + (size_t)(64 * kb) * INW + sc, INW, W1 + (size_t)n0 * DM + 64 * kb, DM, scr, lane); continue; }
         r -= I1;
         if (r < I2) { const int nb = r % (DM / 32), kb = r / (DM / 32), n0 = nb * 32;
             const int pn = n0 >> 8, p = n0 & 255, bj = p >> 7, wc = (p >> 5) & 3; const int L = 256 * pn + 64 * wc + 32 * bj;
@@ -419,12 +413,18 @@
     }
 }
 
-__device__ __forceinline__ void row_pass(const float* src, const float* g, bf16* dst, float* rs1, const float* w_in, const float* b_f, float* logf, int gw, int ngw, int lane) {
+template <bool LOGF>
+__device__ __forceinline__ void row_pass(const float* src, const float* g, bf16* dst, const float* w_in, const float* b_f, float* logf, int gw, int ngw, int lane) {
+    f32x4 gv[4];
+#pragma unroll
+    for (int j = 0; j < 4; ++j) gv[j] = *(const f32x4*)(g + 4 * lane + 256 * j);
     f32x4 wf[4][4][2];
-#pragma unroll
-    for (int j = 0; j < 4; ++j) { const f32x4 gv = *(const f32x4*)(g + 4 * lane + 256 * j);
-#pragma unroll
-        for (int i = 0; i < 4; ++i) { const float* wp = w_in + (size_t)(256 * j + 4 * lane + i) * INW + 1536; wf[j][i][0] = *(const f32x4*)wp * gv[i]; wf[j][i][1] = *(const f32x4*)(wp + 4) * gv[i]; } }
+    if (LOGF) {
+#pragma unroll
+        for (int j = 0; j < 4; ++j)
+#pragma unroll
+            for (int i = 0; i < 4; ++i) { const float* wp = w_in + (size_t)(256 * j + 4 * lane + i) * INW + 1536; wf[j][i][0] = *(const f32x4*)wp; wf[j][i][1] = *(const f32x4*)(wp + 4); }
+    }
     f32x4 nv[4];
     if (gw < M) {
 #pragma unroll
@@ -438,26 +438,29 @@
 #pragma unroll
             for (int j = 0; j < 4; ++j) nv[j] = __builtin_nontemporal_load((const f32x4*)(src + (size_t)(m + ngw) * DM) + lane + 64 * j);
         }
+#pragma unroll
+        for (int j = 0; j < 4; ++j) s += (v[j][0] * v[j][0] + v[j][1] * v[j][1]) + (v[j][2] * v[j][2] + v[j][3] * v[j][3]);
+        const float rs = rsqrtf(wave_sum(s) * (1.f / DM) + NORM_EPS);
+#pragma unroll
+        for (int j = 0; j < 4; ++j) v[j] = v[j] * rs * gv[j];
         unsigned long long* o8 = (unsigned long long*)(dst + (size_t)m * DM) + lane;
 #pragma unroll
         for (int j = 0; j < 4; ++j) o8[64 * j] = (unsigned long long)pk2(v[j][0], v[j][1]) | ((unsigned long long)pk2(v[j][2], v[j][3]) << 32);
-#pragma unroll
-        for (int j = 0; j < 4; ++j) s += (v[j][0] * v[j][0] + v[j][1] * v[j][1]) + (v[j][2] * v[j][2] + v[j][3] * v[j][3]);
-        f32x4 a0 = {0.f, 0.f, 0.f, 0.f}, a1 = {0.f, 0.f, 0.f, 0.f};
-#pragma unroll
-        for (int j = 0; j < 4; ++j)
-#pragma unroll
-            for (int i = 0; i < 4; ++i) { a0 += wf[j][i][0] * v[j][i]; a1 += wf[j][i][1] * v[j][i]; }
-        const float rs = rsqrtf(wave_sum(s) * (1.f / DM) + NORM_EPS);
-        float z[8];
-#pragma unroll
-        for (int hh = 0; hh < 4; ++hh) { z[hh] = wave_sum(a0[hh]); z[4 + hh] = wave_sum(a1[hh]); }
-        float zz = z[0];
-#pragma unroll
-        for (int hh = 1; hh < 8; ++hh) zz = (lane == hh) ? z[hh] : zz;
-        if (lane < 8) { zz = zz * rs + b_f[lane]; const float lf = fminf(zz, 0.f) - log1pf(expf(-fabsf(zz)));
-            const int b = m / SEQ, s_ = m % SEQ; logf[((size_t)(b * NH + lane)) * SEQ + s_] = lf; }
-        if (lane == 8) rs1[m] = rs;
+        if (LOGF) {
+            f32x4 a0 = {0.f, 0.f, 0.f, 0.f}, a1 = {0.f, 0.f, 0.f, 0.f};
+#pragma unroll
+            for (int j = 0; j < 4; ++j)
+#pragma unroll
+                for (int i = 0; i < 4; ++i) { a0 += wf[j][i][0] * v[j][i]; a1 += wf[j][i][1] * v[j][i]; }
+            float z[8];
+#pragma unroll
+            for (int hh = 0; hh < 4; ++hh) { z[hh] = wave_sum(a0[hh]); z[4 + hh] = wave_sum(a1[hh]); }
+            float zz = z[0];
+#pragma unroll
+            for (int hh = 1; hh < 8; ++hh) zz = (lane == hh) ? z[hh] : zz;
+            if (lane < 8) { zz += b_f[lane]; const float lf = fminf(zz, 0.f) - log1pf(expf(-fabsf(zz)));
+                const int b = m / SEQ, s_ = m % SEQ; logf[((size_t)(b * NH + lane)) * SEQ + s_] = lf; }
+        }
     }
 }
 
@@ -593,129 +596,130 @@
     TileRegs t; t.k = *(const u32x4*)(kg + (size_t)(64 * j) * AW); t.v = *(const u32x4*)(vg + (size_t)(64 * j) * AW); t.f = 0.f; if (tid < 64) t.f = F[64 * j + tid]; return t; }
 __device__ __forceinline__ void store_tile(LAS unsigned char* bb, const TileRegs& t, float Fref, int krow, int kch, int tid) {
     *(LAS u32x4*)(bb + krow * KST + kch * 16) = t.k; *(LAS u32x4*)(bb + KB + krow * VST + kch * 16) = t.v; if (tid < 64) ((LAS float*)(bb + KB + VB))[tid] = (Fref - t.f) * LOG2E; }
-__device__ __forceinline__ UnitPre prefetch_unit(const Params& P, int b, int h, int qb, int tid, int wave, int lane) {
-    UnitPre u; const int r32 = lane & 31, hi = lane >> 5, t0 = qb * 256, NT = (t0 + 256) / 64; const size_t rowbase = (size_t)b * SEQ;
-    const bf16* Q = (const bf16*)(P.ws + WS_Q); const bf16* K = (const bf16*)(P.ws + WS_Q + SZ_T); const bf16* V = (const bf16*)(P.ws + WS_Q + 2 * SZ_T);
-    const float* F = (const float*)(P.ws + WS_F) + ((size_t)b * NH + h) * SEQ;
-    const bf16* qp = Q + (rowbase + t0 + 32 * wave + r32) * AW + h * HD + 8 * hi;
-#pragma unroll
-    for (int ds = 0; ds < 4; ++ds) u.qf[ds] = __builtin_nontemporal_load((const bf16x8*)(qp + 16 * ds));
-    u.Fref = F[t0]; const int jl = (lane < NT) ? lane : (NT - 1); u.Fend = F[64 * jl + 63];
-    const int krow = tid >> 3, kch = tid & 7;
-    u.t = load_tile(K + (rowbase + krow) * AW + h * HD + kch * 8, V + (rowbase + krow) * AW + h * HD + kch * 8, F, NT - 1, tid);
-    return u;
+__device__ __forceinline__ void unit_of512(int i, int G, int& b, int& h, int& qb) { const int rest = i >> 3, r = i & 7; qb = ((i / G) & 1) ? r : 7 - r; b = rest & 15; h = rest >> 4; }
+__device__ __forceinline__ void mask_blk(f32x16& p0, f32x16& p1, int kq) {
+#pragma unroll
+    for (int jj = 0; jj < 16; ++jj) { const int kl = (jj & 7) + 16 * (jj >> 3); if (kl > kq) p0[jj] = -INFINITY; if (kl + 32 > kq) p1[jj] = -INFINITY; }
+}
+__device__ __forceinline__ float max32(const f32x16& a, const f32x16& b) {
+    float ma = max3f(a[0], a[1], b[0]), mb = max3f(a[2], a[3], b[1]); ma = max3f(ma, b[2], b[3]);
+#pragma unroll
+    for (int jj = 4; jj < 16; jj += 4) { ma = max3f(ma, a[jj], a[jj + 1]); mb = max3f(mb, a[jj + 2], a[jj + 3]); ma = max3f(ma, b[jj], b[jj + 1]); mb = max3f(mb, b[jj + 2], b[jj + 3]); }
+    float mx = max3f(ma, mb, mb);
+    return max3f(mx, __shfl_xor(mx, 32), mx);
+}
+__device__ __forceinline__ void softmax_blk(f32x16& p0, f32x16& p1, f32x16& o0, f32x16& o1, float& mrun, float& lrun, bf16x8 (&pb)[4]) {
+    const float mx = max32(p0, p1);
+    if (__any(mx > mrun + 8.f)) {
+        const float mnew = max3f(mrun, mx, mx), alpha = ex2(mrun - mnew);
+        mrun = mnew; lrun *= alpha;
+#pragma unroll
+        for (int jj = 0; jj < 16; ++jj) { o0[jj] *= alpha; o1[jj] *= alpha; }
+    }
+    p0 = p0 - mrun; p1 = p1 - mrun;
+#pragma unroll
+    for (int jj = 0; jj < 16; ++jj) { p0[jj] = ex2(p0[jj]); p1[jj] = ex2(p1[jj]); }
+    { const f32x16 sv = p0 + p1; const f32x4 s4 = (f32x4){sv[0], sv[1], sv[2], sv[3]} + (f32x4){sv[4], sv[5], sv[6], sv[7]} + (f32x4){sv[8], sv[9], sv[10], sv[11]} + (f32x4){sv[12], sv[13], sv[14], sv[15]};
+      lrun += (s4[0] + s4[1]) + (s4[2] + s4[3]); }
+#pragma unroll
+    for (int c = 0; c < 4; ++c) { u32x4 w;
+        if (c < 2) { w.x = pk2(p0[8 * c], p0[8 * c + 1]); w.y = pk2(p0[8 * c + 2], p0[8 * c + 3]); w.z = pk2(p0[8 * c + 4], p0[8 * c + 5]); w.w = pk2(p0[8 * c + 6], p0[8 * c + 7]); }
+        else { const int c2 = c - 2; w.x = pk2(p1[8 * c2], p1[8 * c2 + 1]); w.y = pk2(p1[8 * c2 + 2], p1[8 * c2 + 3]); w.z = pk2(p1[8 * c2 + 4], p1[8 * c2 + 5]); w.w = pk2(p1[8 * c2 + 6], p1[8 * c2 + 7]); }
+        pb[c] = __builtin_bit_cast(bf16x8, w); }
+}
+__device__ __forceinline__ void store_o(LAS unsigned char* stg, const f32x16& o0, const f32x16& o1, float inv, int r32, int hi) {
+#pragma unroll
+    for (int g = 0; g < 4; ++g) {
+        u32x2 w0, w1;
+        w0.x = pk2(o0[4 * g] * inv, o0[4 * g + 1] * inv); w0.y = pk2(o0[4 * g + 2] * inv, o0[4 * g + 3] * inv);
+        w1.x = pk2(o1[4 * g] * inv, o1[4 * g + 1] * inv); w1.y = pk2(o1[4 * g + 2] * inv, o1[4 * g + 3] * inv);
+        *(LAS u32x2*)(stg + r32 * 144 + (8 * g + 4 * hi) * 2) = w0; *(LAS u32x2*)(stg + r32 * 144 + (32 + 8 * g + 4 * hi) * 2) = w1;
+    }
 }
 __device__ __forceinline__ void attn_phase(const Params& P, LAS unsigned char* lds, int bx, int G, int tid, int wave, int lane, float skip_thr) {
     const int r32 = lane & 31, hi = lane >> 5, krow = tid >> 3, kch = tid & 7;
-    const int NU = BATCH * NH * 16;
+    const int NU = BATCH * NH * 8;
     const int pr = (r32 & ~12) | ((r32 & 4) << 1) | ((r32 & 8) >> 1);
     const int koff = pr * KST + 16 * hi;
     const int voff = (8 * hi + ((lane & 15) >> 2)) * VST + (16 * ((lane >> 4) & 1) + 4 * (lane & 3)) * 2;
-    if (bx >= NU) return;
-    int b, h, qb; unit_of(bx, G, b, h, qb);
-    UnitPre pre = prefetch_unit(P, b, h, qb, tid, wave, lane);
+    const bf16* Q = (const bf16*)(P.ws + WS_Q); const bf16* K = (const bf16*)(P.ws + WS_Q + SZ_T); const bf16* V = (const bf16*)(P.ws + WS_Q + 2 * SZ_T);
+    bf16* O = (bf16*)(P.ws + WS_ATT);
     for (int i = bx; i < NU; i += G) {
-        const bf16* K = (const bf16*)(P.ws + WS_Q + SZ_T); const bf16* V = (const bf16*)(P.ws + WS_Q + 2 * SZ_T);
-        bf16* O = (bf16*)(P.ws + WS_ATT); const float* F = (const float*)(P.ws + WS_F) + ((size_t)b * NH + h) * SEQ;
-        const size_t rowbase = (size_t)b * SEQ; const int t0 = qb * 256;
-        const int qpos = t0 + 32 * wave + r32;
-        const int NT = (t0 + 256) / 64;
-        bf16x8 qf[4];
-#pragma unroll
-        for (int ds = 0; ds < 4; ++ds) qf[ds] = pre.qf[ds];
-        const float Fref = pre.Fref;
+        int b, h, qb; unit_of512(i, G, b, h, qb);
+        const float* F = (const float*)(P.ws + WS_F) + ((size_t)b * NH + h) * SEQ;
+        const size_t rowbase = (size_t)b * SEQ; const int t0 = qb * 512;
+        const int NT = (t0 + 512) / 64;
+        const int jd = (t0 + 64 * wave) >> 6;
+        const int qposA = t0 + 64 * wave + r32;
+        bf16x8 qa[4], qb_[4];
+        { const bf16* qp = Q + (rowbase + qposA) * AW + h * HD + 8 * hi;
+#pragma unroll
+          for (int ds = 0; ds < 4; ++ds) { qa[ds] = __builtin_nontemporal_load((const bf16x8*)(qp + 16 * ds)); qb_[ds] = __builtin_nontemporal_load((const bf16x8*)(qp + (size_t)32 * AW + 16 * ds)); } }
+        const float Fref = F[t0];
         int j0;
         {
-            const float bl = (Fref - pre.Fend) * LOG2E;
+            const int jl = (lane < NT) ? lane : (NT - 1);
+            const float bl = (Fref - F[64 * jl + 63]) * LOG2E;
             const unsigned long long mk = __ballot((lane < NT) && (bl >= skip_thr));
             j0 = mk ? (int)__builtin_ctzll(mk) : (NT - 1);
             j0 = __builtin_amdgcn_readfirstlane(j0);
-            if (j0 > NT - 4) j0 = NT - 4;
+            if (j0 > NT - 8) j0 = NT - 8;
         }
         const bf16* kg = K + (rowbase + krow) * AW + h * HD + kch * 8;
         const bf16* vg = V + (rowbase + krow) * AW + h * HD + kch * 8;
-        store_tile(lds, pre.t, Fref, krow, kch, tid);
-        TileRegs n1 = load_tile(kg, vg, F, NT - 2, tid);
+        { const TileRegs t = load_tile(kg, vg, F, NT - 1, tid); store_tile(lds, t, Fref, krow, kch, tid); }
         __syncthreads();
-        int nb = b, nh = h, nqb = qb;
-        if (i + G < NU) { unit_of(i + G, G, nb, nh, nqb); pre = prefetch_unit(P, nb, nh, nqb, tid, wave, lane); }
-        f32x16 o0 = {}, o1 = {}; float mrun = -1e30f, lrun = 0.f;
+        f32x16 oa0 = {}, oa1 = {}, ob0 = {}, ob1 = {}; float ma = -1e30f, la = 0.f, mb = -1e30f, lb = 0.f;
         for (int j = NT - 1; j >= j0; --j) {
             const int cur = (NT - 1 - j) & 1;
-            TileRegs n2 = n1;
-            if (j - 2 >= j0) n2 = load_tile(kg, vg, F, j - 2, tid);
-            if (64 * j <= t0 + 32 * wave) {
+            TileRegs n1 = {};
+            if (j > j0) n1 = load_tile(kg, vg, F, j - 1, tid);
+            if (j <= jd) {
                 const LAS unsigned char* bb = lds + cur * BUF;
                 const LAS float* Bl = (const LAS float*)(bb + KB + VB);
-                f32x16 p0, p1;
+                f32x16 a0, a1, b0, b1;
 #pragma unroll
                 for (int g = 0; g < 4; ++g) { const f32x4 t = *(const LAS f32x4*)(Bl + 8 * hi + 16 * (g >> 1) + 4 * (g & 1)); const f32x4 u = *(const LAS f32x4*)(Bl + 32 + 8 * hi + 16 * (g >> 1) + 4 * (g & 1));
 #pragma unroll
-                    for (int q = 0; q < 4; ++q) { p0[4 * g + q] = t[q]; p1[4 * g + q] = u[q]; } }
+                    for (int q = 0; q < 4; ++q) { a0[4 * g + q] = t[q]; a1[4 * g + q] = u[q]; b0[4 * g + q] = t[q]; b1[4 * g + q] = u[q]; } }
 #pragma unroll
                 for (int ds = 0; ds < 4; ++ds) {
                     const bf16x8 k0 = *(const LAS bf16x8*)(bb + koff + 32 * ds), k1 = *(const LAS bf16x8*)(bb + koff + 32 * KST + 32 * ds);
-                    p0 = __builtin_amdgcn_mfma_f32_32x32x16_bf16(k0, qf[ds], p0, 0, 0, 0);
-                    p1 = __builtin_amdgcn_mfma_f32_32x32x16_bf16(k1, qf[ds], p1, 0, 0, 0);
+                    a0 = __builtin_amdgcn_mfma_f32_32x32x16_bf16(k0, qa[ds], a0, 0, 0, 0);
+                    a1 = __builtin_amdgcn_mfma_f32_32x32x16_bf16(k1, qa[ds], a1, 0, 0, 0);
+                    b0 = __builtin_amdgcn_mfma_f32_32x32x16_bf16(k0, qb_[ds], b0, 0, 0, 0);
+                    b1 = __builtin_amdgcn_mfma_f32_32x32x16_bf16(k1, qb_[ds], b1, 0, 0, 0);
                 }
-                if (64 * j + 63 > t0 + 32 * wave) {
-                    const int kq = qpos - 64 * j;
-#pragma unroll
-                    for (int jj = 0; jj < 16; ++jj) { const int kl = 8 * hi + (jj & 7) + 16 * (jj >> 3); if (kl > kq) p0[jj] = -INFINITY; if (kl + 32 > kq) p1[jj] = -INFINITY; }
-                }
-                float ma = max3f(p0[0], p0[1], p1[0]), mb = max3f(p0[2], p0[3], p1[1]); ma = max3f(ma, p1[2], p1[3]);
-#pragma unroll
-                for (int jj = 4; jj < 16; jj += 4) { ma = max3f(ma, p0[jj], p0[jj + 1]); mb = max3f(mb, p0[jj + 2], p0[jj + 3]); ma = max3f(ma, p1[jj], p1[jj + 1]); mb = max3f(mb, p1[jj + 2], p1[jj + 3]); }
-                float mx = max3f(ma, mb, mb);
-                mx = max3f(mx, __shfl_xor(mx, 32), mx);
-                if (__any(mx > mrun + 8.f)) {
-                    const float mnew = max3f(mrun, mx, mx), alpha = ex2(mrun - mnew);
-                    mrun = mnew; lrun *= alpha;
-#pragma unroll
-                    for (int jj = 0; jj < 16; ++jj) { o0[jj] *= alpha; o1[jj] *= alpha; }
-                }
-                p0 = p0 - mrun; p1 = p1 - mrun;
-#pragma unroll
-                for (int jj = 0; jj < 16; ++jj) { p0[jj] = ex2(p0[jj]); p1[jj] = ex2(p1[jj]); }
-                { const f32x16 sv = p0 + p1; const f32x4 s4 = (f32x4){sv[0], sv[1], sv[2], sv[3]} + (f32x4){sv[4], sv[5], sv[6], sv[7]} + (f32x4){sv[8], sv[9], sv[10], sv[11]} + (f32x4){sv[12], sv[13], sv[14], sv[15]};
-                  lrun += (s4[0] + s4[1]) + (s4[2] + s4[3]); }
-                bf16x8 pb[4];
-#pragma unroll
-                for (int c = 0; c < 4; ++c) { u32x4 w;
-                    if (c < 2) { w.x = pk2(p0[8 * c], p0[8 * c + 1]); w.y = pk2(p0[8 * c + 2], p0[8 * c + 3]); w.z = pk2(p0[8 * c + 4], p0[8 * c + 5]); w.w = pk2(p0[8 * c + 6], p0[8 * c + 7]); }
-                    else { const int c2 = c - 2; w.x = pk2(p1[8 * c2], p1[8 * c2 + 1]); w.y = pk2(p1[8 * c2 + 2], p1[8 * c2 + 3]); w.z = pk2(p1[8 * c2 + 4], p1[8 * c2 + 5]); w.w = pk2(p1[8 * c2 + 6], p1[8 * c2 + 7]); }
-                    pb[c] = __builtin_bit_cast(bf16x8, w); }
+                asm volatile("s_nop 15\n\ts_nop 7" : "+v"(a0), "+v"(a1), "+v"(b0), "+v"(b1));
+                if (j == jd) { const int kq = qposA - 64 * j - 8 * hi; mask_blk(a0, a1, kq); mask_blk(b0, b1, kq + 32); }
+                bf16x8 pa[4], pbb[4];
+                softmax_blk(a0, a1, oa0, oa1, ma, la, pa);
+                softmax_blk(b0, b1, ob0, ob1, mb, lb, pbb);
                 const LAS unsigned char* vb = bb + KB + voff;
 #pragma unroll
                 for (int c = 0; c < 4; ++c) {
-                    const s16x4 a0 = vtr(vb + (16 * c) * VST), a1 = vtr(vb + (16 * c + 4) * VST);
-                    const s16x4 b0 = vtr(vb + (16 * c) * VST + 64), b1 = vtr(vb + (16 * c + 4) * VST + 64);
-                    const bf16x8 va = {a0[0], a0[1], a0[2], a0[3], a1[0], a1[1], a1[2], a1[3]};
-                    const bf16x8 vb2 = {b0[0], b0[1], b0[2], b0[3], b1[0], b1[1], b1[2], b1[3]};
-                    o0 = __builtin_amdgcn_mfma_f32_32x32x16_bf16(va, pb[c], o0, 0, 0, 0);
-                    o1 = __builtin_amdgcn_mfma_f32_32x32x16_bf16(vb2, pb[c], o1, 0, 0, 0);
+                    const s16x4 x0 = vtr(vb + (16 * c) * VST), x1 = vtr(vb + (16 * c + 4) * VST);
+                    const s16x4 y0 = vtr(vb + (16 * c) * VST + 64), y1 = vtr(vb + (16 * c + 4) * VST + 64);
+                    const bf16x8 va = {x0[0], x0[1], x0[2], x0[3], x1[0], x1[1], x1[2], x1[3]};
+                    const bf16x8 vb2 = {y0[0], y0[1], y0[2], y0[3], y1[0], y1[1], y1[2], y1[3]};
+                    oa0 = __builtin_amdgcn_mfma_f32_32x32x16_bf16(va, pa[c], oa0, 0, 0, 0);
+                    oa1 = __builtin_amdgcn_mfma_f32_32x32x16_bf16(vb2, pa[c], oa1, 0, 0, 0);
+                    ob0 = __builtin_amdgcn_mfma_f32_32x32x16_bf16(va, pbb[c], ob0, 0, 0, 0);
+                    ob1 = __builtin_amdgcn_mfma_f32_32x32x16_bf16(vb2, pbb[c], ob1, 0, 0, 0);
                 }
             }
             if (j > j0) store_tile(lds + (cur ^ 1) * BUF, n1, Fref, krow, kch, tid);
-            n1 = n2;
             __syncthreads();
         }
-        const float lt = lrun + __shfl_xor(lrun, 32);
-        const float inv = 1.f / lt;
-        LAS unsigned char* stg = lds + OST + wave * OSTW;
-#pragma unroll
-        for (int g = 0; g < 4; ++g) {
-            u32x2 w0, w1;
-            w0.x = pk2(o0[4 * g] * inv, o0[4 * g + 1] * inv); w0.y = pk2(o0[4 * g + 2] * inv, o0[4 * g + 3] * inv);
-            w1.x = pk2(o1[4 * g] * inv, o1[4 * g + 1] * inv); w1.y = pk2(o1[4 * g + 2] * inv, o1[4 * g + 3] * inv);
-            *(LAS u32x2*)(stg + r32 * 144 + (8 * g + 4 * hi) * 2) = w0; *(LAS u32x2*)(stg + r32 * 144 + (32 + 8 * g + 4 * hi) * 2) = w1;
-        }
-        bf16* ow = O + (rowbase + t0 + 32 * wave) * AW + h * HD;
-#pragma unroll
-        for (int q = 0; q < 4; ++q) { const int row = 8 * q + (lane >> 3), ch = lane & 7;
+        LAS unsigned char* stg = lds + OST + wave * (2 * OSTW);
+        { const float lta = la + __shfl_xor(la, 32), ltb = lb + __shfl_xor(lb, 32);
+          store_o(stg, oa0, oa1, 1.f / lta, r32, hi); store_o(stg + OSTW, ob0, ob1, 1.f / ltb, r32, hi); }
+        bf16* ow = O + (rowbase + t0 + 64 * wave) * AW + h * HD;
+#pragma unroll
+        for (int q = 0; q < 8; ++q) { const int row = 8 * q + (lane >> 3), ch = lane & 7;
             const u32x4 v = *(const LAS u32x4*)(stg + row * 144 + ch * 16);
             __builtin_nontemporal_store(v, (u32x4*)(ow + (size_t)row * AW + ch * 8)); }
-        b = nb; h = nh; qb = nqb;
+        __syncthreads();
     }
 }
 }
@@ -723,7 +727,7 @@
 __device__ __forceinline__ void mix_superunit(const Params& P, int su, LAS unsigned char* lds, int tid, int wave, int lane) {
     const int b = su >> 4, c0 = 4 * (su & 15);
     const bf16* ATT = (const bf16*)(P.ws + WS_ATT); const unsigned* HLAC = (const unsigned*)(P.ws + WS_HL);
-    const bf16* LG = (const bf16*)(P.ws + WS_Q + 4 * SZ_T); bf16* MX = (bf16*)(P.ws + WS_MX);
+    const bf16* LG = (const bf16*)(P.ws + WS_Q + 4 * SZ_T); bf16* MX = (bf16*)(P.ws + WS_HA);
     const float* AGGA = (const float*)(P.ws + WS_AGGA) + (size_t)b * NLT * LW + tid; const float* AGGH = (const float*)(P.ws + WS_AGGH) + (size_t)b * NLT * LW + tid;
     LAS float* carr = (LAS float*)lds;
     float carry = 0.f;
@@ -886,13 +890,13 @@
 
     p0_weights(P, lds, gw, ngw, wave, lane);
     for (int i = bx * NTHREADS + tid; i < M; i += G * NTHREADS) ((float*)(P.ws + WS_RSS))[i] = 0.f;
-    for (int rep = 0; rep < REP_P0; ++rep) row_pass(P.x, P.norm1_g, HA, (float*)(P.ws + WS_RS1), P.w_in, P.b_f, (float*)(P.ws + WS_LOGF), gw, ngw, lane);
+    for (int rep = 0; rep < REP_P0; ++rep) row_pass<true>(P.x, P.norm1_g, HA, P.w_in, P.b_f, (float*)(P.ws + WS_LOGF), gw, ngw, lane);
     xcd_barrier(xbar);
 
     if (wave == 0) for (int s = bx; s < BATCH * NH; s += G) cumsum_seq((const float*)(P.ws + WS_LOGF), (float*)(P.ws + WS_F), s, lane);
     {
         pg8::Gemm g{HA, (const pg8::bf16_t*)(P.ws + WS_W1), M, NPROJ, DM}; pg8::StaticOrder S; S.init(M, NPROJ, G, bx);
-        pg8::EpiProj E{(pg8::bf16_t*)(P.ws + WS_Q), SZ_T / 2, P.q_g, P.k_g, QSCALE, (const float*)(P.ws + WS_RS1)};
+        pg8::EpiProj E{(pg8::bf16_t*)(P.ws + WS_Q), SZ_T / 2, P.q_g, P.k_g, QSCALE};
         pg8::gemm_phase<pg8::EpiProj, pg8::StaticOrder, true, true>(lds, g, S, E);
     }
     xcd_barrier(xbar);
@@ -913,8 +917,8 @@
     xcd_barrier(xbar);
 
     {
-        pg8::Gemm g{(const pg8::bf16_t*)(P.ws + WS_MX), (const pg8::bf16_t*)(P.ws + WS_WO), M, DM, DM}; pg8::StaticOrder S; S.init(M, DM, G, bx);
-        pg8::EpiResNorm E{(const pg8::bf16_t*)HA, (pg8::bf16_t*)(P.ws + WS_XB), (float*)(P.ws + WS_RSS), DM};
+        pg8::Gemm g{HA, (const pg8::bf16_t*)(P.ws + WS_WO), M, DM, DM}; pg8::StaticOrder S; S.init(M, DM, G, bx);
+        pg8::EpiResNorm E{P.x, (pg8::bf16_t*)(P.ws + WS_XB), (float*)(P.ws + WS_RSS), DM};
         pg8::gemm_phase<pg8::EpiResNorm, pg8::StaticOrder, true, true>(lds, g, S, E);
     }
     xcd_barrier(xbar);
```
